# Optimization experiments

Hardware: AMD Instinct MI355X
Metric: run time of the kernel (lower is better)

## Reference

```python
"""Hybrid decoder trunk: 4 post-norm (DeepNorm) layers. Each layer is a macaron
half-step SwiGLU FFN, then one token mixer chosen by layer index mod 3
(0: native sparse attention, 1: HGRN2 gated linear recurrence, 2: sliding-window
GQA with attention sinks), then a second half-step SwiGLU FFN. Every mixer is causal.
Input x: (BATCH, SEQ, D_MODEL) float32. Output: (BATCH, SEQ, D_MODEL).
"""
import math
import jax, jax.numpy as jnp
from jax import lax
import numpy as np

D_MODEL = 1024
BATCH = 8
SEQ = 4096
DEPTH = 4

N_MIXERS = 3
REL_BUCKETS = 32
REL_EXACT = REL_BUCKETS // 2
REL_MAX_DIST = 128
ATTN_HEADS = 16
HEAD_DIM = D_MODEL // ATTN_HEADS
NSA_KV_HEADS = 4
NSA_QPG = ATTN_HEADS // NSA_KV_HEADS
CMP_STRIDE = 16
CMP_LEN = 2 * CMP_STRIDE
CMP_HIDDEN = 2 * HEAD_DIM
SEL_BLOCK = 64
SEL_COUNT = 16
NSA_WINDOW = 512
NSA_QBLOCK = 64
NSA_IN = ATTN_HEADS * HEAD_DIM + 6 * NSA_KV_HEADS * HEAD_DIM + 3 * ATTN_HEADS
HGRN_HEADS = 8
HGRN_KDIM = D_MODEL // HGRN_HEADS
HGRN_VDIM = D_MODEL // HGRN_HEADS
HGRN_CHUNK = 64
SWA_KV_HEADS = 2
SWA_QPG = ATTN_HEADS // SWA_KV_HEADS
SWA_WINDOW = 128
SWA_BLOCK = SWA_WINDOW
SWA_IN = ATTN_HEADS * HEAD_DIM + 2 * SWA_KV_HEADS * HEAD_DIM
D_FF = 2816
LN_EPS = 1e-5
RMS_EPS = 1e-6
NEG_INF = -1e30
N_NSA = len(range(0, DEPTH, N_MIXERS))
N_HGRN = len(range(1, DEPTH, N_MIXERS))
N_SWA = len(range(2, DEPTH, N_MIXERS))


F32 = jnp.float32


def _layer_norm(x, g, b):
    xf = x.astype(F32)
    mu = jnp.mean(xf, axis=-1, keepdims=True)
    xc = xf - mu
    var = jnp.mean(xc * xc, axis=-1, keepdims=True)
    return (xc * lax.rsqrt(var + LN_EPS) * g.astype(F32) + b.astype(F32)).astype(x.dtype)


def _swiglu(x, w_gate, w_up, w_down):
    return (jax.nn.silu(x @ w_gate) * (x @ w_up)) @ w_down


def _t5_bucket(dist):
    n = jnp.maximum(dist, 0)
    nf = jnp.maximum(n, 1).astype(F32)
    large = REL_EXACT + (jnp.log(nf / REL_EXACT) / math.log(REL_MAX_DIST / REL_EXACT)
                         * (REL_BUCKETS - REL_EXACT)).astype(jnp.int32)
    return jnp.where(n < REL_EXACT, n, jnp.minimum(large, REL_BUCKETS - 1))


def _rel_bias(table, dist):
    return jnp.moveaxis(table[_t5_bucket(dist)], -1, 0).astype(F32)


def _masked_softmax(logits, valid):
    p = jax.nn.softmax(jnp.where(valid, logits.astype(F32), NEG_INF), axis=-1)
    return jnp.where(valid, p, 0.0)


def _lower_bounds(lb_param):
    sm = jax.nn.softmax(lb_param.astype(F32), axis=0)
    return jnp.cumsum(sm, axis=0) - sm[0]


def _nsa(x, w_in, w_out, cmp_pos, cmp_w1, cmp_w2, rel_bias):
    B, T, _ = x.shape
    dt = x.dtype
    G, Q, Dh = NSA_KV_HEADS, NSA_QPG, HEAD_DIM
    n_cmp = T // CMP_STRIDE - 1
    n_blk = T // SEL_BLOCK
    n_sel = min(SEL_COUNT, n_blk)
    n_qb = T // NSA_QBLOCK
    scale = Dh ** -0.5
    kvw = G * Dh
    h = x @ w_in
    sizes = [ATTN_HEADS * Dh] + [kvw] * 6
    q, k_c, v_c, k_s, v_s, k_w, v_w, gate = jnp.split(h, np.cumsum(sizes).tolist(), axis=-1)

    def heads(z):
        return z.reshape(B, T, G, Dh)

    def compress(z, pos, w1, w2):
        ch = heads(z).reshape(B, T // CMP_STRIDE, CMP_STRIDE, G, Dh)
        blk = jnp.concatenate([ch[:, :-1], ch[:, 1:]], axis=2) + pos[:, None, :]
        hid = jax.nn.gelu(jnp.einsum('bnlgd,lde->bnge', blk, w1))
        return jnp.einsum('bnge,ed->bgnd', hid, w2)

    kc = compress(k_c, cmp_pos[0], cmp_w1[0], cmp_w2[0])
    vc = compress(v_c, cmp_pos[1], cmp_w1[1], cmp_w2[1])
    cmp_end = CMP_STRIDE * jnp.arange(n_cmp, dtype=jnp.int32) + CMP_LEN - 1
    ci = np.arange(n_cmp)[:, None]
    bj = np.arange(n_blk)[None, :]
    overlap = jnp.asarray(((CMP_STRIDE * ci < SEL_BLOCK * (bj + 1)) &
                           (CMP_STRIDE * ci + CMP_LEN > SEL_BLOCK * bj)).astype(np.float32))

    def sel_blocks(z):
        return heads(z).reshape(B, n_blk, SEL_BLOCK, G, Dh).transpose(0, 3, 1, 2, 4)

    ks, vs = sel_blocks(k_s), sel_blocks(v_s)

    def win_keys(z):
        return jnp.pad(heads(z).transpose(0, 2, 1, 3), ((0, 0), (0, 0), (NSA_WINDOW, 0), (0, 0)))

    kw, vw = win_keys(k_w), win_keys(v_w)
    q_blocks = q.reshape(B, n_qb, NSA_QBLOCK, G, Q, Dh).transpose(1, 0, 3, 4, 2, 5)
    g_blocks = jax.nn.sigmoid(gate.astype(F32)).reshape(B, n_qb, NSA_QBLOCK, G, Q, 3).transpose(1, 0, 3, 4, 2, 5)
    bi = jnp.arange(B)[:, None, None, None]
    gi = jnp.arange(G)[None, :, None, None]
    tab_g = rel_bias.reshape(REL_BUCKETS, G, Q).transpose(1, 0, 2)
    blk_ids = jnp.arange(n_blk, dtype=jnp.int32)
    tok_in_blk = jnp.arange(SEL_BLOCK, dtype=jnp.int32)
    win_off = jnp.arange(NSA_WINDOW + NSA_QBLOCK, dtype=jnp.int32)

    def block(args):
        qb, gb, qi = args
        t = qi * NSA_QBLOCK + jnp.arange(NSA_QBLOCK, dtype=jnp.int32)
        d_c = t[:, None] - cmp_end[None, :]
        l_c = (jnp.einsum('bgqtd,bgnd->bgqtn', qb, kc).astype(F32) * scale
               + _rel_bias(rel_bias, d_c).reshape(G, Q, NSA_QBLOCK, n_cmp))
        p_c = _masked_softmax(l_c, d_c >= 0)
        o_c = jnp.einsum('bgqtn,bgnd->bgqtd', p_c.astype(dt), vc)
        imp = jnp.einsum('bgqtn,nj->bgtj', p_c, overlap)
        cur = (t // SEL_BLOCK)[:, None]
        forced = (blk_ids == 0) | (blk_ids == cur) | (blk_ids == cur - 1)
        imp = jnp.where(blk_ids > cur, -1e9, jnp.where(forced, 1e9, imp))
        _, idx = lax.top_k(imp, n_sel)
        k_g = ks[bi, gi, idx].reshape(B, G, NSA_QBLOCK, n_sel * SEL_BLOCK, Dh)
        v_g = vs[bi, gi, idx].reshape(B, G, NSA_QBLOCK, n_sel * SEL_BLOCK, Dh)
        pos = (idx[..., None] * SEL_BLOCK + tok_in_blk).reshape(B, G, NSA_QBLOCK, n_sel * SEL_BLOCK)
        d_s = t[:, None] - pos
        b_s = tab_g[gi, _t5_bucket(d_s)].transpose(0, 1, 4, 2, 3).astype(F32)
        l_s = jnp.einsum('bgqtd,bgtsd->bgqts', qb, k_g).astype(F32) * scale + b_s
        p_s = _masked_softmax(l_s, (d_s >= 0)[:, :, None])
        o_s = jnp.einsum('bgqts,bgtsd->bgqtd', p_s.astype(dt), v_g)
        start = qi * NSA_QBLOCK
        k_wb = lax.dynamic_slice_in_dim(kw, start, NSA_WINDOW + NSA_QBLOCK, axis=2)
        v_wb = lax.dynamic_slice_in_dim(vw, start, NSA_WINDOW + NSA_QBLOCK, axis=2)
        s_abs = start - NSA_WINDOW + win_off
        d_w = t[:, None] - s_abs[None, :]
        valid_w = (d_w >= 0) & (d_w < NSA_WINDOW) & (s_abs >= 0)[None, :]
        l_w = (jnp.einsum('bgqtd,bgsd->bgqts', qb, k_wb).astype(F32) * scale
               + _rel_bias(rel_bias, d_w).reshape(G, Q, NSA_QBLOCK, NSA_WINDOW + NSA_QBLOCK))
        p_w = _masked_softmax(l_w, valid_w)
        o_w = jnp.einsum('bgqts,bgsd->bgqtd', p_w.astype(dt), v_wb)
        return (gb[..., 0:1] * o_c + gb[..., 1:2] * o_s + gb[..., 2:3] * o_w).astype(dt)

    o = lax.map(block, (q_blocks, g_blocks, jnp.arange(n_qb, dtype=jnp.int32)))
    o = o.transpose(1, 0, 4, 2, 3, 5).reshape(B, T, D_MODEL)
    return o @ w_out


def _hgrn2(x, w_in, w_out, norm_gain, lb):
    B, T, _ = x.shape
    H, K, V, C = HGRN_HEADS, HGRN_KDIM, HGRN_VDIM, HGRN_CHUNK
    n_ch = T // C
    h = (x @ w_in).astype(F32)
    zq, zf, zi, zg = jnp.split(h, 4, axis=-1)
    lbf = lb.astype(F32)
    q = jax.nn.silu(zq)
    log_f = jnp.logaddexp(jnp.log(lbf), jnp.log1p(-lbf) + jax.nn.log_sigmoid(zf))
    k = (1.0 - lbf) * jax.nn.sigmoid(-zf)

    def chunks(z, d):
        return z.reshape(B, n_ch, C, H, d).transpose(1, 0, 3, 2, 4)

    causal = jnp.tril(jnp.ones((C, C), dtype=bool))[None, None, :, :, None]

    def step(S, inp):
        qc, kc, vc, gc = inp
        bcum = jnp.cumsum(gc, axis=2)
        o_inter = jnp.einsum('bhck,bhkv->bhcv', qc * jnp.exp(bcum), S)
        diff = jnp.where(causal, bcum[:, :, :, None, :] - bcum[:, :, None, :, :], -jnp.inf)
        a = jnp.einsum('bhtk,bhsk,bhtsk->bhts', qc, kc, jnp.exp(diff))
        o_intra = jnp.einsum('bhts,bhsv->bhtv', a, vc)
        b_last = bcum[:, :, -1]
        S_new = (jnp.exp(b_last)[..., None] * S
                 + jnp.einsum('bhsk,bhsv->bhkv', kc * jnp.exp(b_last[:, :, None] - bcum), vc))
        return S_new, o_inter + o_intra

    S0 = jnp.zeros((B, H, K, V), F32)
    _, o = lax.scan(step, S0, (chunks(q, K), chunks(k, K), chunks(zi, V), chunks(log_f, K)))
    o = o.transpose(1, 0, 3, 2, 4).reshape(B, T, H, V)
    o = o * lax.rsqrt(jnp.mean(o * o, axis=-1, keepdims=True) + RMS_EPS) * norm_gain.astype(F32)
    o = o * jax.nn.silu(zg.reshape(B, T, H, V))
    return o.reshape(B, T, D_MODEL).astype(x.dtype) @ w_out


def _swa(x, w_in, w_out, sinks, rel_bias):
    B, T, _ = x.shape
    nb = T // SWA_BLOCK
    Kv, Q, Dh, L = SWA_KV_HEADS, SWA_QPG, HEAD_DIM, SWA_BLOCK
    scale = Dh ** -0.5
    h = x @ w_in
    q, k, v = jnp.split(h, [ATTN_HEADS * Dh, ATTN_HEADS * Dh + Kv * Dh], axis=-1)
    q = q.reshape(B, nb, L, Kv, Q, Dh)

    def band(z):
        z = jnp.pad(z.reshape(B, T, Kv, Dh), ((0, 0), (L, 0), (0, 0), (0, 0))).reshape(B, nb + 1, L, Kv, Dh)
        return jnp.concatenate([z[:, :-1], z[:, 1:]], axis=2)

    kb, vb = band(k), band(v)
    tl = jnp.arange(L, dtype=jnp.int32)
    sl = jnp.arange(2 * L, dtype=jnp.int32)
    dist = tl[:, None] + L - sl[None, :]
    bias = _rel_bias(rel_bias, dist).reshape(Kv, Q, L, 2 * L)
    abs_s = jnp.arange(nb, dtype=jnp.int32)[:, None] * L - L + sl[None, :]
    valid = ((dist >= 0) & (dist < SWA_WINDOW))[None] & (abs_s >= 0)[:, None, :]
    logits = jnp.einsum('bntgqd,bnsgd->bngqts', q, kb).astype(F32) * scale + bias
    logits = jnp.where(valid[None, :, None, None], logits, NEG_INF)
    sink = sinks.astype(F32).reshape(Kv, Q)[None, None, :, :, None, None]
    m = jnp.maximum(jnp.max(logits, axis=-1, keepdims=True), sink)
    e = jnp.exp(logits - m)
    p = e / (jnp.sum(e, axis=-1, keepdims=True) + jnp.exp(sink - m))
    o = jnp.einsum('bngqts,bnsgd->bntgqd', p.astype(x.dtype), vb).reshape(B, T, D_MODEL)
    return o @ w_out


def setup_inputs(seed: int = 0) -> dict:
    key = jax.random.key(seed)
    ks = jax.random.split(key, 22)
    beta = (8.0 * DEPTH) ** -0.25
    D = D_MODEL

    def nrm(k, shape, scale):
        return jax.random.normal(k, shape, F32) * scale

    return {
        'x': nrm(ks[0], (BATCH, SEQ, D), 1.0),
        'rel_bias': nrm(ks[1], (REL_BUCKETS, ATTN_HEADS), 0.5),
        'ln_gain': 1.0 + nrm(ks[2], (DEPTH, 3, D), 0.02),
        'ln_bias': nrm(ks[3], (DEPTH, 3, D), 0.02),
        'ffn1_w_gate': nrm(ks[4], (DEPTH, D, D_FF), D ** -0.5),
        'ffn1_w_up': nrm(ks[5], (DEPTH, D, D_FF), D ** -0.5),
        'ffn1_w_down': nrm(ks[6], (DEPTH, D_FF, D), beta * D_FF ** -0.5),
        'ffn2_w_gate': nrm(ks[7], (DEPTH, D, D_FF), D ** -0.5),
        'ffn2_w_up': nrm(ks[8], (DEPTH, D, D_FF), D ** -0.5),
        'ffn2_w_down': nrm(ks[9], (DEPTH, D_FF, D), beta * D_FF ** -0.5),
        'nsa_w_in': nrm(ks[10], (N_NSA, D, NSA_IN), D ** -0.5),
        'nsa_w_out': nrm(ks[11], (N_NSA, D, D), beta * D ** -0.5),
        'nsa_cmp_pos': nrm(ks[12], (N_NSA, 2, CMP_LEN, HEAD_DIM), 0.1),
        'nsa_cmp_w1': nrm(ks[13], (N_NSA, 2, CMP_LEN, HEAD_DIM, CMP_HIDDEN), (CMP_LEN * HEAD_DIM) ** -0.5),
        'nsa_cmp_w2': nrm(ks[14], (N_NSA, 2, CMP_HIDDEN, HEAD_DIM), CMP_HIDDEN ** -0.5),
        'hgrn_w_in': nrm(ks[15], (N_HGRN, D, 4 * D), D ** -0.5),
        'hgrn_w_out': nrm(ks[16], (N_HGRN, D, D), beta * D ** -0.5),
        'hgrn_norm_gain': 1.0 + nrm(ks[17], (N_HGRN, HGRN_VDIM), 0.02),
        'hgrn_lb': nrm(ks[18], (DEPTH, D), 1.0),
        'swa_w_in': nrm(ks[19], (N_SWA, D, SWA_IN), D ** -0.5),
        'swa_w_out': nrm(ks[20], (N_SWA, D, D), beta * D ** -0.5),
        'swa_sinks': nrm(ks[21], (N_SWA, ATTN_HEADS), 0.5),
    }


def reference(x, rel_bias, ln_gain, ln_bias, ffn1_w_gate, ffn1_w_up, ffn1_w_down,
              ffn2_w_gate, ffn2_w_up, ffn2_w_down, nsa_w_in, nsa_w_out, nsa_cmp_pos,
              nsa_cmp_w1, nsa_cmp_w2, hgrn_w_in, hgrn_w_out, hgrn_norm_gain, hgrn_lb,
              swa_w_in, swa_w_out, swa_sinks):
    alpha = (2.0 * DEPTH) ** 0.25
    lbs = _lower_bounds(hgrn_lb)
    for i in range(DEPTH):
        x = _layer_norm(alpha * x + 0.5 * _swiglu(x, ffn1_w_gate[i], ffn1_w_up[i], ffn1_w_down[i]),
                        ln_gain[i, 0], ln_bias[i, 0])
        kind, slot = i % N_MIXERS, i // N_MIXERS
        if kind == 0:
            y = _nsa(x, nsa_w_in[slot], nsa_w_out[slot], nsa_cmp_pos[slot], nsa_cmp_w1[slot],
                     nsa_cmp_w2[slot], rel_bias)
        elif kind == 1:
            y = _hgrn2(x, hgrn_w_in[slot], hgrn_w_out[slot], hgrn_norm_gain[slot], lbs[i])
        else:
            y = _swa(x, swa_w_in[slot], swa_w_out[slot], swa_sinks[slot], rel_bias)
        x = _layer_norm(alpha * x + y, ln_gain[i, 1], ln_bias[i, 1])
        x = _layer_norm(alpha * x + 0.5 * _swiglu(x, ffn2_w_gate[i], ffn2_w_up[i], ffn2_w_down[i]),
                        ln_gain[i, 2], ln_bias[i, 2])
    return x
```

## Files before the change

### kernel.hip

```cpp
#include <hip/hip_runtime.h>
#include <hip/hip_cooperative_groups.h>
#include <cstdio>
namespace cg = cooperative_groups;

typedef unsigned short bf16_t;
typedef short bf16x8 __attribute__((ext_vector_type(8)));
typedef short s16x4 __attribute__((ext_vector_type(4)));
typedef float f32x4 __attribute__((ext_vector_type(4)));
typedef float f32x16 __attribute__((ext_vector_type(16)));
typedef unsigned u32x2 __attribute__((ext_vector_type(2)));
typedef unsigned u32x4 __attribute__((ext_vector_type(4)));
#define LAS __attribute__((address_space(3)))
#define DI __device__ __forceinline__

constexpr int MTOK = 32768, DM = 1024, DFF = 2816, SEQ = 4096, NB = 8;
constexpr float ALPHA = 1.681792830507429f;
constexpr size_t MiB = 1ull << 20;
constexpr size_t W_GU1 = 0, W_D1 = 11534336, W_GU2 = 17301504, W_D2 = 28835840, W_IN = 34603008, W_OUT = 42991616,
                 W_W1T = 45088768, W_W2T = 46137344, W_C = 46170112;
constexpr size_t C_GU1 = W_C, C_GU2 = C_GU1 + 2 * 5632 * 4, C_IN = C_GU2 + 2 * 5632 * 4, C_POSB = C_IN + 2 * 4096 * 4,
                 C_LBV = C_POSB + 2 * 256 * 4, C_BTAB = C_LBV + 1024 * 4, C_END = C_BTAB + 16 * 132 * 4;
constexpr size_t WS_TB = 48 * MiB, WS_BIG = 112 * MiB, WS_O = 432 * MiB, WS_MISC = 496 * MiB;
constexpr size_t WS_STATS = WS_MISC, WS_SUMSQ = WS_STATS + 3 * MiB, WS_KC = WS_SUMSQ + 1 * MiB, WS_VC = WS_KC + 1 * MiB, WS_BAR = WS_VC + 1 * MiB, WS_END = WS_BAR + 16384;
static_assert(C_END <= 48 * MiB, "weights region");
constexpr int LDS_BYTES = 144 * 1024;

struct P {
  const float *x, *rel_bias, *ln_gain, *ln_bias, *f1g, *f1u, *f1d, *f2g, *f2u, *f2d, *nsa_win, *nsa_wout, *nsa_pos, *nsa_w1, *nsa_w2,
      *hg_win, *hg_wout, *hg_gain, *hg_lb, *swa_win, *swa_wout, *swa_sinks;
  float* out; unsigned char* ws;
  int rep_nsa, rep_conv, rep_cmp, rep_misc, rep_down, rep_hg;
};

DI unsigned pk2(float a, float b) { typedef __bf16 bf2 __attribute__((ext_vector_type(2))); bf2 v; v[0] = (__bf16)a; v[1] = (__bf16)b; return __builtin_bit_cast(unsigned, v); }
DI bf16_t f2bf(float a) { return __builtin_bit_cast(unsigned short, (__bf16)a); }
DI float bf2f(bf16_t v) { return __uint_as_float(((unsigned)v) << 16); }
DI int lane_id_() { int l; asm volatile("v_mbcnt_lo_u32_b32 %0, -1, 0\n\tv_mbcnt_hi_u32_b32 %0, -1, %0" : "=v"(l)); return l; }
DI float sigmoidf_(float v) { return __builtin_amdgcn_rcpf(1.0f + __builtin_amdgcn_exp2f(-1.4426950408889634f * v)); }


#define XB_TMO      128
#define XB_XCNT(j)  (256  + 64 * (j))
#define XB_XSUB(j)  (1280 + 64 * (j))
#define XB_XGEN(j)  (2304 + 64 * (j))
#define XB_TOP      3328
#define XB_TOPGEN   3392
#define XCD_BAR_WORDS 3456
#define XB_SPIN_CAP (1u << 20)
DI unsigned xb_ld(unsigned* p)              { return __hip_atomic_load(p, __ATOMIC_RELAXED, __HIP_MEMORY_SCOPE_AGENT); }
DI unsigned xb_add(unsigned* p, unsigned v) { return __hip_atomic_fetch_add(p, v, __ATOMIC_RELAXED, __HIP_MEMORY_SCOPE_AGENT); }
DI unsigned xb_xcc_id() { return (unsigned)__builtin_amdgcn_s_getreg((3 << 11) | 20) & 0xFu; }
#define XB_SPIN(cond, bar) do { unsigned _sp = 0; while (cond) { __builtin_amdgcn_s_sleep(1); \
    if ((++_sp & 255u) == 0u) { if (xb_ld(&(bar)[XB_TMO])) break; if (_sp > XB_SPIN_CAP) { atomicAdd(&(bar)[XB_TMO], 1u); break; } } } } while (0)
struct XcdBarrier { unsigned* bar; unsigned x; volatile LAS unsigned* st; };
DI XcdBarrier xcd_barrier_post(int wv, unsigned* bar, volatile LAS unsigned* st) {
  XcdBarrier b; b.bar = bar; b.x = xb_xcc_id(); b.st = st;
  if (wv == 0 && lane_id_() == 0) (void)xb_add(&bar[XB_XCNT(b.x)], 1u);
  return b;
}
DI void xcd_barrier_complete(unsigned* bar, unsigned x, unsigned& nloc, unsigned& nx) {
  const unsigned G = gridDim.x * gridDim.y * gridDim.z;
  unsigned sum, cnt, mine, sp = 0u;
  for (;;) {
    sum = 0u; cnt = 0u; mine = 0u;
#pragma unroll 1
    for (unsigned j = 0; j < 16; ++j) { const unsigned c = xb_ld(&bar[XB_XCNT(j)]); sum += c; cnt += (c > 0u) ? 1u : 0u; mine = (j == x) ? c : mine; }
    if (sum == G) break;
    __builtin_amdgcn_s_sleep(1);
    if ((++sp & 255u) == 0u) { if (xb_ld(&bar[XB_TMO])) break; if (sp > XB_SPIN_CAP) { atomicAdd(&bar[XB_TMO], 1u); break; } }
  }
  nloc = mine > 0u ? mine : 1u; nx = cnt > 0u ? cnt : 1u;
}
DI void xcd_barrier(int wv, const XcdBarrier& b) {
  asm volatile("s_waitcnt vmcnt(0)" ::: "memory");
  __syncthreads();
  if (wv == 0 && lane_id_() == 0) {
    unsigned* bar = b.bar;
    __builtin_amdgcn_s_waitcnt(0);
    unsigned nloc = b.st[0], nx = b.st[1];
    if (nloc == 0u) { xcd_barrier_complete(bar, b.x, nloc, nx); b.st[0] = nloc; b.st[1] = nx; }
    const unsigned old = xb_add(&bar[XB_XSUB(b.x)], 1u);
    const unsigned gen = old / nloc;
    if (old + 1u == (gen + 1u) * nloc) {
      __builtin_amdgcn_fence(__ATOMIC_RELEASE, "agent");
      asm volatile("s_waitcnt vmcnt(0)" ::: "memory");
      const unsigned og = xb_add(&bar[XB_TOP], 1u);
      const unsigned tg = og / nx;
      if (og + 1u == (tg + 1u) * nx) xb_add(&bar[XB_TOPGEN], 1u);
      else XB_SPIN(xb_ld(&bar[XB_TOPGEN]) == tg, bar);
      __builtin_amdgcn_fence(__ATOMIC_ACQUIRE, "agent");
      xb_add(&bar[XB_XGEN(b.x)], 1u);
      asm volatile("s_waitcnt vmcnt(0)" ::: "memory");
    } else {
      XB_SPIN(xb_ld(&bar[XB_XGEN(b.x)]) == gen, bar);
      __builtin_amdgcn_fence(__ATOMIC_ACQUIRE, "agent");
      asm volatile("s_waitcnt vmcnt(0)" ::: "memory");
    }
  }
  __syncthreads();
}

namespace pg8 {
constexpr int BM = 256, BK = 64, HALF = 128, HTB = HALF * BK * 2, STAGE_BYTES = 8 * HTB, NXCD = 8, WGM = 8;
DI int lds_byte(int r, int c) { const int st = (r >> 4) * 2 + (c >> 5), rr = r & 15, cc = c & 31, ob = rr * 64 + cc * 2; return st * 1024 + (ob ^ (((ob >> 9) & 1) << 5)); }
DI void stage_rc(int b, int& R, int& C) { const int st = b / 1024, sb = b % 1024, swz = sb ^ (((sb >> 9) & 1) << 5); R = (st >> 1) * 16 + swz / 64; C = (st & 1) * 32 + (swz % 64) / 2; }
struct Unit { int pm, pn; };
struct Gemm { const bf16_t* A; const bf16_t* Bt; int M, N, K; };
struct StaticOrder {
  int nM, nN, nwg, G, c;
  DI void init(int M, int N, int G_, int c_) { nM = M / BM; nN = N / BM; nwg = nM * nN; G = G_; c = c_; }
  DI bool next(int i, Unit& u) const {
    const long L = (long)i * G + c; if (L >= nwg) return false;
    int wgid = (int)L; { const int q = nwg / NXCD, r = nwg % NXCD, xcd = wgid % NXCD, off = wgid / NXCD; wgid = (xcd < r ? xcd * (q + 1) : r * (q + 1) + (xcd - r) * q) + off; }
    const int nig = WGM * nN, gid = wgid / nig, fm = gid * WGM, gsz = (nM - fm) < WGM ? (nM - fm) : WGM;
    u.pm = fm + ((wgid % nig) % gsz); u.pn = (wgid % nig) / gsz; return true;
  }
};
template <class Epi>
DI void gemm_phase(int wv, LAS unsigned char* lds, const Gemm g, const StaticOrder& S, const Epi& E) {
  int tid_ = wv * 64 + lane_id_(); asm volatile("" : "+v"(tid_)); const int tid = tid_, wid = __builtin_amdgcn_readfirstlane(tid >> 6), lane = tid & 63, wr = wid >> 2, wc = wid & 3, fr = lane & 15, fq = lane >> 4;
  const int K = g.K, nt = K / BK;
  unsigned voffA[2];
#pragma unroll
  for (int i = 0; i < 2; ++i) { int R, C; stage_rc(tid * 16 + i * 8192, R, C); voffA[i] = (unsigned)(R * K + C) * 2u; }
  const size_t kstep = (size_t)(BK * 2), hstep = (size_t)HALF * K * 2, tstep = 2 * hstep;
  const unsigned ldsw = (unsigned)wid * 1024u;
  const int aoff = lds_byte(wr * 64 + fr, fq * 8), boff = lds_byte(wc * 32 + fr, fq * 8);
#define PG8_SA(b, h) (((b) * 2 + (h)) * HTB)
#define PG8_SB(b, h) ((4 + (b) * 2 + (h)) * HTB)
#define PG8_STAGE(bufoff, gbase, voff) do { _Pragma("unroll") for (int _i = 0; _i < 2; ++_i) \
    __builtin_amdgcn_global_load_lds((const unsigned*)((const char*)(gbase) + (voff)[_i]), (LAS unsigned*)(lds + (bufoff) + ldsw + _i * 8192), 16, 0, 0); } while (0)
#define PG8_LDA(dst, b, h) do { _Pragma("unroll") for (int m = 0; m < 4; ++m) _Pragma("unroll") for (int k = 0; k < 2; ++k) dst[m][k] = *(const LAS bf16x8*)(lds + PG8_SA(b, h) + aoff + m * 2048 + k * 1024); } while (0)
#define PG8_LDB(dst, b, h) do { _Pragma("unroll") for (int n = 0; n < 2; ++n) _Pragma("unroll") for (int k = 0; k < 2; ++k) dst[n][k] = *(const LAS bf16x8*)(lds + PG8_SB(b, h) + boff + n * 2048 + k * 1024); } while (0)
#define PG8_MMA(ai, bj, At, Bt) do { __builtin_amdgcn_s_setprio(1); _Pragma("unroll") for (int m = 0; m < 4; ++m) _Pragma("unroll") for (int n = 0; n < 2; ++n) _Pragma("unroll") for (int k = 0; k < 2; ++k) \
    acc[ai][bj][m][n] = __builtin_amdgcn_mfma_f32_16x16x32_bf16(Bt[n][k], At[m][k], acc[ai][bj][m][n], 0, 0, 0); __builtin_amdgcn_s_setprio(0); } while (0)
#define PG8_WAIT_V(n) asm volatile("s_waitcnt vmcnt(" #n ")" ::: "memory")
#define PG8_WAIT_L(n) asm volatile("s_waitcnt lgkmcnt(" #n ")" ::: "memory")
#define PG8_BAR __builtin_amdgcn_s_barrier()
#define PG8_SCHED __builtin_amdgcn_sched_barrier(0)
  Unit cur, nxt; int ui = 0;
  if (!S.next(0, cur)) return;
  f32x4 acc[2][2][4][2];
#pragma unroll
  for (int a = 0; a < 2; ++a)
#pragma unroll
    for (int b = 0; b < 2; ++b)
#pragma unroll
      for (int m = 0; m < 4; ++m)
#pragma unroll
        for (int n = 0; n < 2; ++n) acc[a][b][m][n] = (f32x4){0.f, 0.f, 0.f, 0.f};
  bf16x8 At[4][2], B0[2][2], B1[2][2];
  const char* cA = (const char*)g.A + (size_t)cur.pm * tstep; const char* cB = (const char*)g.Bt + (size_t)cur.pn * tstep;
  PG8_STAGE(PG8_SB(0, 0), cB, voffA); PG8_STAGE(PG8_SA(0, 0), cA, voffA); PG8_STAGE(PG8_SB(0, 1), cB + hstep, voffA); PG8_STAGE(PG8_SA(0, 1), cA + hstep, voffA);
  if (wr == 1) PG8_BAR;
  PG8_WAIT_V(4); PG8_BAR;
  PG8_STAGE(PG8_SB(1, 0), cB + kstep, voffA); PG8_STAGE(PG8_SA(1, 0), cA + kstep, voffA); PG8_STAGE(PG8_SB(1, 1), cB + hstep + kstep, voffA);
  PG8_WAIT_V(6); PG8_BAR;
  for (;;) {
    const bool has_next = S.next(ui + 1, nxt);
    const char* nA = has_next ? (const char*)g.A + (size_t)nxt.pm * tstep : cA; const char* nB = has_next ? (const char*)g.Bt + (size_t)nxt.pn * tstep : cB;
    for (int t = 0; t < nt; t += 2) {
      const bool last = (t == nt - 2);
      const char* a1 = cA + (size_t)(t + 1) * kstep;
      const char* a2 = last ? nA : cA + (size_t)(t + 2) * kstep; const char* b2 = last ? nB : cB + (size_t)(t + 2) * kstep;
      const char* a3 = a2 + kstep; const char* b3 = b2 + kstep;
      PG8_LDB(B0, 0, 0); PG8_SCHED; PG8_LDA(At, 0, 0); PG8_STAGE(PG8_SA(1, 1), a1 + hstep, voffA);
      PG8_WAIT_L(8); PG8_BAR; PG8_WAIT_L(0); PG8_MMA(0, 0, At, B0); PG8_BAR; PG8_SCHED;
      PG8_LDB(B1, 0, 1); PG8_STAGE(PG8_SB(0, 0), b2, voffA);
      PG8_BAR; PG8_WAIT_L(0); PG8_MMA(0, 1, At, B1); PG8_BAR;
      PG8_LDA(At, 0, 1); PG8_STAGE(PG8_SA(0, 0), a2, voffA);
      PG8_BAR; PG8_WAIT_L(0); PG8_MMA(1, 0, At, B0); PG8_BAR; PG8_SCHED;
      PG8_STAGE(PG8_SB(0, 1), b2 + hstep, voffA);
      PG8_WAIT_V(6); PG8_BAR; PG8_MMA(1, 1, At, B1); PG8_BAR;
      PG8_LDB(B0, 1, 0); PG8_SCHED; PG8_LDA(At, 1, 0); PG8_STAGE(PG8_SA(0, 1), a2 + hstep, voffA);
      PG8_WAIT_L(8); PG8_BAR; PG8_WAIT_L(0); PG8_MMA(0, 0, At, B0); PG8_BAR; PG8_SCHED;
      PG8_LDB(B1, 1, 1); PG8_STAGE(PG8_SB(1, 0), b3, voffA);
      PG8_BAR; PG8_WAIT_L(0); PG8_MMA(0, 1, At, B1); PG8_BAR;
      PG8_LDA(At, 1, 1); PG8_STAGE(PG8_SA(1, 0), a3, voffA);
      PG8_BAR; PG8_WAIT_L(0); PG8_MMA(1, 0, At, B0); PG8_BAR; PG8_SCHED;
      PG8_STAGE(PG8_SB(1, 1), b3 + hstep, voffA);
      PG8_WAIT_V(6); PG8_BAR; PG8_MMA(1, 1, At, B1); PG8_BAR;
    }
    E(acc, cur, wr, wc, fr, fq);
    if (!has_next) break;
#pragma unroll
    for (int a = 0; a < 2; ++a)
#pragma unroll
      for (int b = 0; b < 2; ++b)
#pragma unroll
        for (int m = 0; m < 4; ++m)
#pragma unroll
          for (int n = 0; n < 2; ++n) acc[a][b][m][n] = (f32x4){0.f, 0.f, 0.f, 0.f};
    cur = nxt; cA = nA; cB = nB; ++ui;
  }
  PG8_WAIT_V(0);
  if (wr == 0) PG8_BAR;
  PG8_BAR;
}
}
DI void row_affine(const float* stats, int row, float& a, float& bb, float& mu, float& rstd) {
  if (stats) { const float s = stats[2 * row], ss = stats[2 * row + 1]; mu = s * (1.0f / 1024.0f); const float var = fmaxf(ss * (1.0f / 1024.0f) - mu * mu, 0.f); rstd = rsqrtf(var + 1e-5f); a = rstd; bb = -rstd * mu; }
  else { a = 1.f; bb = 0.f; mu = 0.f; rstd = 1.f; }
}
struct EpiUp {
  bf16_t* H; const float* stats; const float* c1; const float* c2;
  DI void operator()(const f32x4 (&acc)[2][2][4][2], const pg8::Unit& u, int wr, int wc, int fr, int fq) const {
    const int colg = u.pn * 256 + wc * 32 + 8 * fq, hcol = u.pn * 128 + wc * 32 + 8 * fq;
    f32x4 c1g[2], c2g[2], c1u[2], c2u[2];
#pragma unroll
    for (int n = 0; n < 2; ++n) { c1g[n] = *(const f32x4*)(c1 + colg + 4 * n); c2g[n] = *(const f32x4*)(c2 + colg + 4 * n); c1u[n] = *(const f32x4*)(c1 + colg + 128 + 4 * n); c2u[n] = *(const f32x4*)(c2 + colg + 128 + 4 * n); }
#pragma unroll
    for (int ai = 0; ai < 2; ++ai)
#pragma unroll
      for (int m = 0; m < 4; ++m) {
        const int row = u.pm * 256 + ai * 128 + wr * 64 + m * 16 + fr; float a, bb, mu, rstd; row_affine(stats, row, a, bb, mu, rstd);
        u32x4 w;
#pragma unroll
        for (int n = 0; n < 2; ++n) {
          const f32x4 gv = acc[ai][0][m][n] * a + c1g[n] * bb + c2g[n], uv = acc[ai][1][m][n] * a + c1u[n] * bb + c2u[n];
          float h[4];
#pragma unroll
          for (int j = 0; j < 4; ++j) h[j] = gv[j] * sigmoidf_(gv[j]) * uv[j];
          w[2 * n] = pk2(h[0], h[1]); w[2 * n + 1] = pk2(h[2], h[3]);
        }
        *(u32x4*)(H + (size_t)row * DFF + hcol) = w;
        asm volatile("" ::: "memory");
      }
  }
};
struct EpiRes {
  float* T; const float* Tin; const float* stats_prev; const float* g; const float* b; float* stats_new; bf16_t* tb; float scale;
  DI void operator()(const f32x4 (&acc)[2][2][4][2], const pg8::Unit& u, int wr, int wc, int fr, int fq) const {
    const int col0 = u.pn * 256 + wc * 32 + 8 * fq;
    f32x4 gv[2][2], bv[2][2];
#pragma unroll
    for (int bj = 0; bj < 2; ++bj)
#pragma unroll
      for (int n = 0; n < 2; ++n) { gv[bj][n] = *(const f32x4*)(g + col0 + bj * 128 + 4 * n); bv[bj][n] = *(const f32x4*)(b + col0 + bj * 128 + 4 * n); }
#pragma unroll
    for (int ai = 0; ai < 2; ++ai)
#pragma unroll
      for (int m = 0; m < 4; ++m) {
        const int row = u.pm * 256 + ai * 128 + wr * 64 + m * 16 + fr; float a, bb, mu, rstd; row_affine(stats_prev, row, a, bb, mu, rstd);
        float rs = 0.f, rq = 0.f;
#pragma unroll
        for (int bj = 0; bj < 2; ++bj) {
          u32x4 w;
#pragma unroll
          for (int n = 0; n < 2; ++n) {
            const size_t off = (size_t)row * DM + col0 + bj * 128 + 4 * n;
            f32x4 tp = *(const f32x4*)(Tin + off);
            if (stats_prev) tp = (tp - mu) * rstd * gv[bj][n] + bv[bj][n];
            const f32x4 tn = tp * ALPHA + acc[ai][bj][m][n] * scale;
            *(f32x4*)(T + off) = tn;
            w[2 * n] = pk2(tn[0], tn[1]); w[2 * n + 1] = pk2(tn[2], tn[3]);
            rs += tn[0] + tn[1] + tn[2] + tn[3]; rq += tn[0] * tn[0] + tn[1] * tn[1] + tn[2] * tn[2] + tn[3] * tn[3];
          }
          *(u32x4*)(tb + (size_t)row * DM + col0 + bj * 128) = w;
        }
        rs += __shfl_xor(rs, 16); rs += __shfl_xor(rs, 32); rq += __shfl_xor(rq, 16); rq += __shfl_xor(rq, 32);
        if (fq == 0) { atomicAdd(stats_new + 2 * row, rs); atomicAdd(stats_new + 2 * row + 1, rq); }
        asm volatile("" ::: "memory");
      }
  }
};
struct EpiIn {
  int mode; bf16_t* h; int ld; const float* stats; const float* c1; const float* c2; const float* lbv;
  bf16_t *hq, *hk, *hv, *hg; _Float16* hlf;
  template <int SECT>
  DI void body(const f32x4 (&acc)[2][2][4][2], const pg8::Unit& u, int wr, int wc, int fr, int fq) const {
    const int col0 = u.pn * 256 + wc * 32 + 8 * fq;
#pragma unroll
    for (int ai = 0; ai < 2; ++ai)
#pragma unroll
      for (int m = 0; m < 4; ++m) {
        const int row = u.pm * 256 + ai * 128 + wr * 64 + m * 16 + fr; float a, bb, mu, rstd; row_affine(stats, row, a, bb, mu, rstd);
#pragma unroll
        for (int bj = 0; bj < 2; ++bj) {
          const int col = col0 + bj * 128;
          f32x4 v[2];
#pragma unroll
          for (int n = 0; n < 2; ++n) v[n] = acc[ai][bj][m][n] * a + (*(const f32x4*)(c1 + col + 4 * n)) * bb + *(const f32x4*)(c2 + col + 4 * n);
          if (SECT < 0) { u32x4 w; w[0] = pk2(v[0][0], v[0][1]); w[1] = pk2(v[0][2], v[0][3]); w[2] = pk2(v[1][0], v[1][1]); w[3] = pk2(v[1][2], v[1][3]); *(u32x4*)(h + (size_t)row * ld + col) = w; }
          else {
            const int cc = col & 1023; const size_t off = (size_t)row * 1024 + cc;
            if (SECT == 0 || SECT == 3) { u32x4 w;
#pragma unroll
              for (int n = 0; n < 2; ++n) { w[2 * n] = pk2(v[n][0] * sigmoidf_(v[n][0]), v[n][1] * sigmoidf_(v[n][1])); w[2 * n + 1] = pk2(v[n][2] * sigmoidf_(v[n][2]), v[n][3] * sigmoidf_(v[n][3])); }
              *(u32x4*)((SECT == 0 ? hq : hg) + off) = w; }
            else if (SECT == 1) {
              typedef _Float16 h8 __attribute__((ext_vector_type(8))); h8 lf; u32x4 w;
#pragma unroll
              for (int n = 0; n < 2; ++n) { const f32x4 lb = *(const f32x4*)(lbv + cc + 4 * n); float kk[4];
#pragma unroll
                for (int j = 0; j < 4; ++j) { kk[j] = (1.0f - lb[j]) * __builtin_amdgcn_rcpf(1.0f + __builtin_amdgcn_exp2f(1.4426950408889634f * v[n][j])); lf[4 * n + j] = (_Float16)__logf(1.0f - kk[j]); }
                w[2 * n] = pk2(kk[0], kk[1]); w[2 * n + 1] = pk2(kk[2], kk[3]); }
              *(u32x4*)(hk + off) = w; *(h8*)(hlf + off) = lf;
            }
            else { u32x4 w; w[0] = pk2(v[0][0], v[0][1]); w[1] = pk2(v[0][2], v[0][3]); w[2] = pk2(v[1][0], v[1][1]); w[3] = pk2(v[1][2], v[1][3]); *(u32x4*)(hv + off) = w; }
          }
        }
        asm volatile("" ::: "memory");
      }
  }
  DI void operator()(const f32x4 (&acc)[2][2][4][2], const pg8::Unit& u, int wr, int wc, int fr, int fq) const {
    if (mode == 0) body<-1>(acc, u, wr, wc, fr, fq);
    else { const int sect = u.pn >> 2;
      if (sect == 0) body<0>(acc, u, wr, wc, fr, fq); else if (sect == 1) body<1>(acc, u, wr, wc, fr, fq); else if (sect == 2) body<2>(acc, u, wr, wc, fr, fq); else body<3>(acc, u, wr, wc, fr, fq); }
  }
};

DI void conv_strip(int wv, LAS unsigned char* lds, const float* src, int ldn, int K, int n0, int nvalid, bf16_t* dst, int dstrow0, const float* g, const float* b, float* c1, float* c2, bool perm = true) {
  LAS bf16_t* tile = (LAS bf16_t*)lds;
  LAS float* red = (LAS float*)(lds + 64 * 72 * 2);
  int tid_ = wv * 64 + lane_id_(); asm volatile("" : "+v"(tid_)); const int tid = tid_, kr = tid >> 4, nc = (tid & 15) * 4;
  const bool colok = (n0 + nc) < nvalid;
  float s1[4] = {0.f, 0.f, 0.f, 0.f}, s2[4] = {0.f, 0.f, 0.f, 0.f};
  for (int k0 = 0; k0 < K; k0 += 64) {
    f32x4 w[2];
#pragma unroll
    for (int rr = 0; rr < 2; ++rr) { const int k = k0 + kr + rr * 32; w[rr] = colok ? *(const f32x4*)(src + (size_t)k * ldn + n0 + nc) : (f32x4){0.f, 0.f, 0.f, 0.f}; }
    __syncthreads();
#pragma unroll
    for (int rr = 0; rr < 2; ++rr) { const int k = k0 + kr + rr * 32; const float gk = g ? g[k] : 1.0f, bk = b ? b[k] : 0.0f;
#pragma unroll
      for (int j = 0; j < 4; ++j) { const bf16_t v = f2bf(w[rr][j] * gk); tile[(nc + j) * 72 + kr + rr * 32] = v; s1[j] += bf2f(v); s2[j] += bk * w[rr][j]; } }
    __syncthreads();
    { const int n = tid >> 3, kc = (tid & 7) * 8; const int cc = n & 31, slot = (n & 32) + (perm ? 16 * ((cc >> 2) & 1) + 4 * (cc >> 3) + (cc & 3) : cc);
      *(u32x4*)(dst + (size_t)(dstrow0 + slot) * K + k0 + kc) = *(const LAS u32x4*)(tile + n * 72 + kc); }
  }
  if (c1) {
    __syncthreads();
#pragma unroll
    for (int j = 0; j < 4; ++j) { red[kr * 64 + nc + j] = s1[j]; red[2048 + kr * 64 + nc + j] = s2[j]; }
    __syncthreads();
    if (tid < 128) { const int n = tid & 63, which = tid >> 6; float s = 0.f; for (int i = 0; i < 32; ++i) s += red[which * 2048 + i * 64 + n]; (which ? c2 : c1)[dstrow0 + n] = s; }
  }
  __syncthreads();
}

DI void convert_phase(int wv, const P& p, int L, LAS unsigned char* lds) {
  const int kind = L % 3, slot = L / 3;
  const int nin = kind == 0 ? 44 : (kind == 1 ? 64 : 20);
  const int njobs = 208 + nin + 16 + (kind == 0 ? 6 : 0);
  unsigned char* ws = p.ws;
  for (int j = blockIdx.x; j < njobs; j += gridDim.x) {
    if (j < 208) {
      const int f = j / 104, jj = j % 104;
      const float* lg = p.ln_gain + (size_t)(L * 3 + (f == 0 ? -1 : 1)) * DM; const float* lbias = p.ln_bias + (size_t)(L * 3 + (f == 0 ? -1 : 1)) * DM;
      const bool fold = !(L == 0 && f == 0);
      float* cbase = (float*)(ws + (f == 0 ? C_GU1 : C_GU2));
      if (jj < 88) {
        const int up = jj / 44, s = jj % 44, n0 = s * 64;
        const float* src = (f == 0 ? (up ? p.f1u : p.f1g) : (up ? p.f2u : p.f2g)) + (size_t)L * DM * DFF;
        conv_strip(wv, lds, src, DFF, DM, n0, DFF, (bf16_t*)(ws + (f == 0 ? W_GU1 : W_GU2)), (n0 >> 7) * 256 + (n0 & 127) + up * 128, fold ? lg : nullptr, fold ? lbias : nullptr, cbase, cbase + 5632);
      } else {
        const int s = jj - 88;
        const float* src = (f == 0 ? p.f1d : p.f2d) + (size_t)L * DFF * DM;
        conv_strip(wv, lds, src, DM, DFF, s * 64, DM, (bf16_t*)(ws + (f == 0 ? W_D1 : W_D2)), s * 64, nullptr, nullptr, nullptr, nullptr);
      }
    } else if (j < 208 + nin) {
      const int s = j - 208; const float* lg = p.ln_gain + (size_t)(L * 3) * DM; const float* lbias = p.ln_bias + (size_t)(L * 3) * DM;
      const float* src = kind == 0 ? p.nsa_win + (size_t)slot * DM * 2608 : (kind == 1 ? p.hg_win + (size_t)slot * DM * 4096 : p.swa_win + (size_t)slot * DM * 1280);
      const int ldn = kind == 0 ? 2608 : (kind == 1 ? 4096 : 1280);
      float* cbase = (float*)(ws + C_IN);
      conv_strip(wv, lds, src, ldn, DM, s * 64, ldn, (bf16_t*)(ws + W_IN), s * 64, lg, lbias, cbase, cbase + 4096);
    } else if (j < 208 + nin + 16) {
      const int s = j - 208 - nin;
      const float* src = kind == 0 ? p.nsa_wout + (size_t)slot * DM * DM : (kind == 1 ? p.hg_wout + (size_t)slot * DM * DM : p.swa_wout + (size_t)slot * DM * DM);
      conv_strip(wv, lds, src, DM, DM, s * 64, DM, (bf16_t*)(ws + W_OUT), s * 64, nullptr, nullptr, nullptr, nullptr);
    } else {
      const int s = j - 208 - nin - 16;
      if (s < 4) { const int kv = s >> 1, st = s & 1; float* pb = (float*)(ws + C_POSB) + kv * 256;
        conv_strip(wv, lds, p.nsa_w1 + ((size_t)slot * 2 + kv) * 2048 * 128, 128, 2048, st * 64, 128, (bf16_t*)(ws + W_W1T) + (size_t)kv * 128 * 2048, st * 64, nullptr, p.nsa_pos + ((size_t)slot * 2 + kv) * 2048, pb + 128, pb, false); }
      else { const int kv = s - 4; conv_strip(wv, lds, p.nsa_w2 + ((size_t)slot * 2 + kv) * 128 * 64, 64, 128, 0, 64, (bf16_t*)(ws + W_W2T) + (size_t)kv * 64 * 128, 0, nullptr, nullptr, nullptr, nullptr, false); }
    }
  }
}

DI void init_phase(int wv, const P& p) {
  int tid_ = wv * 64 + lane_id_(); asm volatile("" : "+v"(tid_)); const size_t gtid = (size_t)blockIdx.x * 512 + tid_, gsz = (size_t)gridDim.x * 512;
  for (size_t i = gtid; i < (4 * MiB) / 16; i += gsz) ((f32x4*)(p.ws + WS_STATS))[i] = (f32x4){0.f, 0.f, 0.f, 0.f};
  for (size_t i = gtid; i < (size_t)MTOK * DM / 4; i += gsz) { const f32x4 v = ((const f32x4*)p.x)[i]; u32x2 w; w.x = pk2(v[0], v[1]); w.y = pk2(v[2], v[3]); ((u32x2*)(p.ws + WS_TB))[i] = w; }
  if (gtid < 16 * 132) { const int hd = (int)gtid / 132, d = (int)gtid % 132; int bk;
    if (d < 16) bk = d; else { const float v = logf((float)d / 16.0f) / 2.0794415416798357f * 16.0f; bk = 16 + (int)v; if (bk > 31 || d >= 128) bk = 31; }
    ((float*)(p.ws + C_BTAB))[gtid] = p.rel_bias[bk * 16 + hd]; }
  if (gtid < 1024) { const float a0 = p.hg_lb[gtid], a1 = p.hg_lb[1024 + gtid], a2 = p.hg_lb[2048 + gtid], a3 = p.hg_lb[3072 + gtid];
    const float mx = fmaxf(fmaxf(a0, a1), fmaxf(a2, a3)); const float e0 = expf(a0 - mx), e1 = expf(a1 - mx), e2 = expf(a2 - mx), e3 = expf(a3 - mx);
    ((float*)(p.ws + C_LBV))[gtid] = e1 / (e0 + e1 + e2 + e3); }
}

DI void final_ln(int wv, const P& p, const float* stats, const float* g, const float* b) {
  int tid_ = wv * 64 + lane_id_(); asm volatile("" : "+v"(tid_)); const size_t gtid = (size_t)blockIdx.x * 512 + tid_, gsz = (size_t)gridDim.x * 512;
  for (size_t i = gtid; i < (size_t)MTOK * DM / 4; i += gsz) {
    const int row = (int)(i >> 8), c = (int)(i & 255) * 4; float a, bb, mu, rstd; row_affine(stats, row, a, bb, mu, rstd);
    const f32x4 v = ((const f32x4*)p.out)[i]; ((f32x4*)p.out)[i] = (v - mu) * rstd * (*(const f32x4*)(g + c)) + *(const f32x4*)(b + c);
  }
}
#define MFMA32(a, b, c) __builtin_amdgcn_mfma_f32_32x32x16_bf16((a), (b), (c), 0, 0, 0)
#define MFMA16(a, b, c) __builtin_amdgcn_mfma_f32_16x16x32_bf16((a), (b), (c), 0, 0, 0)
DI int crow(int reg, int h) { return (reg & 3) + 8 * (reg >> 2) + 4 * h; }
constexpr int KS_STRIDE = 72;

struct KVRegs { u32x4 k; bf16x8 v; };
DI void kv_load(KVRegs& r, const bf16_t* kg, const bf16_t* vg, size_t ldg, int tid) {
  asm volatile("" : "+v"(tid));
  const int key = tid >> 3, d8 = (tid & 7) * 8;
  r.k = *(const u32x4*)(kg + (size_t)key * ldg + d8); r.v = *(const bf16x8*)(vg + (size_t)key * ldg + d8);
}
DI void kv_store(const KVRegs& r, LAS bf16_t* Ks, LAS bf16_t* Vt, int vstride, int vcol0, int tid) {
  asm volatile("" : "+v"(tid));
  const int key = tid >> 3, d8 = (tid & 7) * 8;
  *(LAS u32x4*)(Ks + key * KS_STRIDE + d8) = r.k;
#pragma unroll
  for (int i = 0; i < 8; ++i) Vt[(d8 + i) * vstride + vcol0 + key] = (bf16_t)r.v[i];
}
DI void attn_scores(const LAS bf16_t* Ks, const bf16x8 (&qf)[4], int r, int h, f32x16 (&s)[2]) {
#pragma unroll
  for (int sub = 0; sub < 2; ++sub) {
    f32x16 a;
#pragma unroll
    for (int i = 0; i < 16; ++i) a[i] = 0.f;
#pragma unroll
    for (int ks = 0; ks < 4; ++ks) { const bf16x8 kf = *(const LAS bf16x8*)(Ks + (sub * 32 + r) * KS_STRIDE + ks * 16 + 8 * h); a = MFMA32(kf, qf[ks], a); }
    s[sub] = a;
  }
}
constexpr float QK_SCALE2 = 0.125f * 1.4426950408889634f;
DI void attn_logits(f32x16 (&s)[2], int t, int tw, int nt, int h, int base, int stride, int dmax, bool ok, const LAS float* btl) {
  const int dmin = tw - (base + 63 * stride), dmaxw = tw + nt - 1 - base;
  const bool far = dmin >= 128, interior = dmin >= 0 && dmaxw < dmax;
  const float bfar = btl[128];
  if (far && interior) {
#pragma unroll
    for (int sub = 0; sub < 2; ++sub)
#pragma unroll
      for (int reg = 0; reg < 16; ++reg) s[sub][reg] = ok ? s[sub][reg] * QK_SCALE2 + bfar : -1e30f;
  } else {
#pragma unroll
    for (int sub = 0; sub < 2; ++sub)
#pragma unroll
      for (int reg = 0; reg < 16; ++reg) {
        const int kk = sub * 32 + crow(reg, h); const int d = t - (base + kk * stride);
        const bool valid = (d >= 0) && (d < dmax) && ok;
        float bias; if (far) bias = bfar; else { const int di = d < 0 ? 0 : (d > 128 ? 128 : d); bias = btl[di]; }
        s[sub][reg] = valid ? s[sub][reg] * QK_SCALE2 + bias : -1e30f;
      }
  }
}
DI void attn_pv(const LAS bf16_t* Vt, int vstride, const f32x16 (&p)[2], f32x16 (&O)[2], int r, int h) {
#pragma unroll
  for (int sub = 0; sub < 2; ++sub)
#pragma unroll
    for (int s2 = 0; s2 < 2; ++s2) {
      u32x4 pp;
#pragma unroll
      for (int j = 0; j < 4; ++j) pp[j] = pk2(p[sub][8 * s2 + 2 * j], p[sub][8 * s2 + 2 * j + 1]);
      const bf16x8 pf = __builtin_bit_cast(bf16x8, pp);
#pragma unroll
      for (int dt = 0; dt < 2; ++dt) {
        const LAS bf16_t* vp = Vt + (dt * 32 + r) * vstride + sub * 32 + 16 * s2 + 4 * h;
        const s16x4 lo = *(const LAS s16x4*)vp, hi = *(const LAS s16x4*)(vp + 8);
        const bf16x8 vf = __builtin_shufflevector(lo, hi, 0, 1, 2, 3, 4, 5, 6, 7);
        O[dt] = MFMA32(vf, pf, O[dt]);
      }
    }
}
template <bool WITH_O>
DI void attn_online(f32x16 (&s)[2], float& m, float& l, f32x16 (&O)[2]) {
  float mx = -1e30f;
#pragma unroll
  for (int sub = 0; sub < 2; ++sub)
#pragma unroll
    for (int reg = 0; reg < 16; ++reg) mx = fmaxf(mx, s[sub][reg]);
  mx = fmaxf(mx, __shfl_xor(mx, 32));
  const float mn = fmaxf(m, mx);
  const bool grow = mn > m;
  float ls = 0.f;
#pragma unroll
  for (int sub = 0; sub < 2; ++sub)
#pragma unroll
    for (int reg = 0; reg < 16; ++reg) { const float e = __builtin_amdgcn_exp2f(s[sub][reg] - mn); s[sub][reg] = e; ls += e; }
  if (__any(grow)) {
    const float al = __builtin_amdgcn_exp2f(m - mn); m = mn;
    l = l * al + ls;
    if (WITH_O) {
#pragma unroll
      for (int dt = 0; dt < 2; ++dt)
#pragma unroll
        for (int reg = 0; reg < 16; ++reg) O[dt][reg] *= al;
    }
  } else l += ls;
}
DI void attn_tile(const LAS bf16_t* Ks, const LAS bf16_t* Vt, int vstride, const bf16x8 (&qf)[4], f32x16 (&O)[2], float& m, float& l,
                  int t, int tw, int nt, int r, int h, int base, int stride, int dmax, bool ok, const LAS float* btl) {
  f32x16 s[2];
  attn_scores(Ks, qf, r, h, s);
  attn_logits(s, t, tw, nt, h, base, stride, dmax, ok, btl);
  attn_online<true>(s, m, l, O);
  attn_pv(Vt, vstride, s, O, r, h);
}
DI void zero_o(f32x16 (&O)[2]) {
#pragma unroll
  for (int dt = 0; dt < 2; ++dt)
#pragma unroll
    for (int reg = 0; reg < 16; ++reg) O[dt][reg] = 0.f;
}

DI void nsa_compress_phase(int wv, const P& p, LAS unsigned char* lds) {
  const bf16_t* hb = (const bf16_t*)(p.ws + WS_BIG); const int ld = 2816;
  int tid_ = wv * 64 + lane_id_(); asm volatile("" : "+v"(tid_)); const int tid = tid_, wid = wv, lane = tid & 63, fr = lane & 15, fq = lane >> 4;
  const int pw = wid & 3, half = wid >> 2;
  LAS bf16_t* hid = (LAS bf16_t*)lds + pw * 16 * 136;
  LAS f32x4* part = (LAS f32x4*)(lds + 32768) + pw * 8 * 64;
  for (int base = blockIdx.x * 4; base < 1024; base += gridDim.x * 4) {
    const int task = base + pw;
    const int kv = task >> 9, b = (task >> 6) & 7, g = (task >> 4) & 3, n0 = (task & 15) * 16;
    const bf16_t* w1t = (const bf16_t*)(p.ws + W_W1T) + (size_t)kv * 128 * 2048; const bf16_t* w2t = (const bf16_t*)(p.ws + W_W2T) + (size_t)kv * 64 * 128;
    const float* posb = (const float*)(p.ws + C_POSB) + kv * 256;
    const int colb = 1024 + kv * 256 + g * 64;
    int n = n0 + fr; if (n > 254) n = 254;
    f32x4 acc[8];
#pragma unroll
    for (int i = 0; i < 8; ++i) acc[i] = (f32x4){0.f, 0.f, 0.f, 0.f};
#pragma unroll 2
    for (int l = 16 * half; l < 16 * half + 16; ++l) {
#pragma unroll
      for (int dk = 0; dk < 2; ++dk) {
        const bf16x8 af = *(const bf16x8*)(hb + (size_t)(b * SEQ + 16 * n + l) * ld + colb + dk * 32 + fq * 8);
#pragma unroll
        for (int nt = 0; nt < 8; ++nt) { const bf16x8 bfr = *(const bf16x8*)(w1t + (size_t)(nt * 16 + fr) * 2048 + l * 64 + dk * 32 + fq * 8); acc[nt] = MFMA16(af, bfr, acc[nt]); }
      }
    }
    if (half) {
#pragma unroll
      for (int nt = 0; nt < 8; ++nt) part[nt * 64 + lane] = acc[nt];
    }
    __syncthreads();
    if (!half) {
#pragma unroll
      for (int nt = 0; nt < 8; ++nt) { const float pbv = posb[nt * 16 + fr]; const f32x4 o2 = part[nt * 64 + lane];
#pragma unroll
        for (int j = 0; j < 4; ++j) { const float v = acc[nt][j] + o2[j] + pbv; const float u = 0.7978845608028654f * (v + 0.044715f * v * v * v); const float th = 1.0f - 2.0f * __builtin_amdgcn_rcpf(1.0f + __expf(2.0f * u));
          hid[(4 * fq + j) * 136 + nt * 16 + fr] = f2bf(0.5f * v * (1.0f + th)); } }
    }
    __syncthreads();
    if (!half) {
      f32x4 o[4];
#pragma unroll
      for (int i = 0; i < 4; ++i) o[i] = (f32x4){0.f, 0.f, 0.f, 0.f};
#pragma unroll
      for (int ks = 0; ks < 4; ++ks) { const bf16x8 af = *(const LAS bf16x8*)(hid + fr * 136 + ks * 32 + fq * 8);
#pragma unroll
        for (int nt = 0; nt < 4; ++nt) { const bf16x8 bfr = *(const bf16x8*)(w2t + (size_t)(nt * 16 + fr) * 128 + ks * 32 + fq * 8); o[nt] = MFMA16(af, bfr, o[nt]); } }
      bf16_t* dst = (bf16_t*)(p.ws + (kv ? WS_VC : WS_KC)) + (size_t)((b * 4 + g) * 256) * 64;
#pragma unroll
      for (int nt = 0; nt < 4; ++nt)
#pragma unroll
        for (int j = 0; j < 4; ++j) { const int nn = n0 + 4 * fq + j; dst[(size_t)nn * 64 + nt * 16 + fr] = nn > 254 ? (bf16_t)0 : f2bf(o[nt][j]); }
    }
    __syncthreads();
  }
}

DI void nsa_attn_phase(int wv, const P& p, LAS unsigned char* lds) {
  const bf16_t* hb = (const bf16_t*)(p.ws + WS_BIG); const int ld = 2816;
  bf16_t* ob = (bf16_t*)(p.ws + WS_O);
  LAS bf16_t* KsB[2] = {(LAS bf16_t*)lds, (LAS bf16_t*)(lds + 17920)}; LAS bf16_t* VtB[2] = {(LAS bf16_t*)(lds + 9216), (LAS bf16_t*)(lds + 17920 + 9216)};
  LAS bf16_t* KC = (LAS bf16_t*)(lds + 35840); LAS bf16_t* VCT = (LAS bf16_t*)(lds + 72704);
  LAS float* OUTL = (LAS float*)(lds + 35840);
  LAS float* G4s = (LAS float*)(lds + 105984); LAS float* Lsm = (LAS float*)(lds + 122368); LAS float* BT = (LAS float*)(lds + 138752);
  LAS unsigned* SELM = (LAS unsigned*)(lds + 140864); LAS unsigned* UNI = (LAS unsigned*)(lds + 141376);
  for (int it = blockIdx.x; it < 2048; it += gridDim.x) {
    int tid_ = wv * 64 + lane_id_(); asm volatile("" : "+v"(tid_)); const int tid = tid_, wid = wv, lane = tid & 63, r = lane & 31, h = lane >> 5, tl = r >> 2, hd = r & 3;
    const int c = it & 255, ii = it >> 8, bg = c >> 3, b = bg >> 2, g = bg & 3, j8 = c & 7;
    const int qi = (ii & 1) ? (16 * (ii >> 1) + 15 - j8) : (16 * (ii >> 1) + j8);
    const int t0 = 64 * qi, tw = t0 + 8 * wid, t = tw + tl, head = g * 4 + hd;
    const int nct = (4 * qi + 2) / 64 + 1;
    __syncthreads();
    { KVRegs ka, kb; const bf16_t* kcg = (const bf16_t*)(p.ws + WS_KC) + (size_t)((b * 4 + g) * 256) * 64; const bf16_t* vcg = (const bf16_t*)(p.ws + WS_VC) + (size_t)((b * 4 + g) * 256) * 64;
      kv_load(ka, kcg, vcg, 64, tid); if (nct > 1) kv_load(kb, kcg + 64 * 64, vcg + 64 * 64, 64, tid);
      kv_store(ka, KC, VCT, 260, 0, tid); if (nct > 1) kv_store(kb, KC + 64 * KS_STRIDE, VCT, 260, 64, tid);
      if (nct > 2) { kv_load(ka, kcg + 128 * 64, vcg + 128 * 64, 64, tid); if (nct > 3) kv_load(kb, kcg + 192 * 64, vcg + 192 * 64, 64, tid);
        kv_store(ka, KC + 128 * KS_STRIDE, VCT, 260, 128, tid); if (nct > 3) kv_store(kb, KC + 192 * KS_STRIDE, VCT, 260, 192, tid); } }
    for (int i = tid; i < 4 * 132; i += 512) BT[i] = ((const float*)(p.ws + C_BTAB))[g * 4 * 132 + i] * 1.4426950408889634f;
    if (tid < 128) SELM[tid] = 0u; if (tid < 2) UNI[tid] = 0u;
    bf16x8 qf[4];
#pragma unroll
    for (int ks = 0; ks < 4; ++ks) qf[ks] = *(const bf16x8*)(hb + (size_t)(b * SEQ + t) * ld + head * 64 + ks * 16 + 8 * h);
    const size_t rowoff = (size_t)(b * SEQ + t) * ld;
    const float gc = sigmoidf_(bf2f(hb[rowoff + 2560 + head * 3 + 0])), gs = sigmoidf_(bf2f(hb[rowoff + 2560 + head * 3 + 1])), gw = sigmoidf_(bf2f(hb[rowoff + 2560 + head * 3 + 2]));
    const LAS float* btl = BT + hd * 132;
    KVRegs kvr; { const size_t go = (size_t)(b * SEQ) * ld + g * 64; kv_load(kvr, hb + go + 1536, hb + go + 1792, ld, tid); }
    __syncthreads();
    f32x16 O[2];
    float m = -1e30f, l = 0.f;
#pragma unroll 1
    for (int tile = 0; tile < nct; ++tile) { f32x16 s[2]; attn_scores(KC + tile * 64 * KS_STRIDE, qf, r, h, s); attn_logits(s, t, tw, 8, h, 16 * (tile * 64) + 31, 16, 0x7fffffff, true, btl); attn_online<false>(s, m, l, O); }
    { const float lt = l + __shfl_xor(l, 32); const float inv = (m > -1e29f && lt > 0.f) ? 1.0f / lt : 0.f;
      zero_o(O);
#pragma unroll 1
      for (int tile = 0; tile < nct; ++tile) {
        f32x16 s[2]; attn_scores(KC + tile * 64 * KS_STRIDE, qf, r, h, s); attn_logits(s, t, tw, 8, h, 16 * (tile * 64) + 31, 16, 0x7fffffff, true, btl);
        LAS float* gp = G4s + (8 * wid + tl) * 64 + 16 * tile + h; asm volatile("" : "+v"(gp));
#pragma unroll
        for (int sub = 0; sub < 2; ++sub) {
#pragma unroll
          for (int reg = 0; reg < 16; ++reg) { const float v = s[sub][reg]; s[sub][reg] = v > -1e29f ? __builtin_amdgcn_exp2f(v - m) * inv : 0.f; }
#pragma unroll
          for (int lg = 0; lg < 4; ++lg) { float G = s[sub][4 * lg] + s[sub][4 * lg + 1] + s[sub][4 * lg + 2] + s[sub][4 * lg + 3], Lv = s[sub][4 * lg + 3];
            G += __shfl_xor(G, 1); G += __shfl_xor(G, 2); Lv += __shfl_xor(Lv, 1); Lv += __shfl_xor(Lv, 2);
            if (hd == 0) { gp[8 * sub + 2 * lg] = G; gp[4096 + 8 * sub + 2 * lg] = Lv; } }
        }
        attn_pv(VCT + tile * 64, 260, s, O, r, h);
      }
    }
    __syncthreads();
#pragma unroll
    for (int dt = 0; dt < 2; ++dt)
#pragma unroll
      for (int reg = 0; reg < 16; ++reg) OUTL[(dt * 16 + reg) * 512 + tid] = gc * O[dt][reg];
    if (qi < 16) { const unsigned long long full = (qi == 63) ? ~0ull : ((1ull << (qi + 1)) - 1ull);
      int tsel = tid; asm volatile("" : "+v"(tsel));
      if (tsel < 64) { SELM[2 * tsel] = (unsigned)full; SELM[2 * tsel + 1] = (unsigned)(full >> 32); } if (tsel == 0) { UNI[0] = (unsigned)full; UNI[1] = (unsigned)(full >> 32); } }
    else {
      int tsel = tid; asm volatile("" : "+v"(tsel));
      const int tok = tsel >> 3, jj = tsel & 7, hiJ = qi - 2;
#pragma unroll
      for (int e = 0; e < 8; ++e) { const int j = jj * 8 + e; if (j >= 1 && j <= hiJ) G4s[tok * 64 + j] += Lsm[tok * 64 + j - 1]; }
      __syncthreads();
      float mine[8]; int cnt[8];
#pragma unroll
      for (int e = 0; e < 8; ++e) { const int j = jj * 8 + e; mine[e] = (j >= 1 && j <= hiJ) ? G4s[tok * 64 + j] : 0.f; cnt[e] = 0; }
      for (int j2 = 1; j2 <= hiJ; ++j2) { const float v = G4s[tok * 64 + j2];
#pragma unroll
        for (int e = 0; e < 8; ++e) { const int j = jj * 8 + e; cnt[e] += (v > mine[e] || (v == mine[e] && j2 < j)) ? 1 : 0; } }
      unsigned long long bits = 0ull;
#pragma unroll
      for (int e = 0; e < 8; ++e) { const int j = jj * 8 + e; if (j >= 1 && j <= hiJ && cnt[e] < 13) bits |= 1ull << j; }
      if (jj == 0) bits |= 1ull | (1ull << qi) | (1ull << (qi - 1));
      const unsigned blo = (unsigned)bits, bhi = (unsigned)(bits >> 32);
      if (blo) { atomicOr((unsigned*)&SELM[2 * tok], blo); atomicOr((unsigned*)&UNI[0], blo); }
      if (bhi) { atomicOr((unsigned*)&SELM[2 * tok + 1], bhi); atomicOr((unsigned*)&UNI[1], bhi); }
    }
    __syncthreads();
    int buf = 0;
    { const unsigned long long selm = (unsigned long long)SELM[2 * (8 * wid + tl)] | ((unsigned long long)SELM[2 * (8 * wid + tl) + 1] << 32);
      unsigned long long rem = (unsigned long long)UNI[0] | ((unsigned long long)UNI[1] << 32);
      m = -1e30f; l = 0.f; zero_o(O);
      const int jw0 = qi > 8 ? qi - 8 : 0;
#pragma unroll 1
      while (rem) {
        const int j = __builtin_ctzll(rem); rem &= rem - 1ull;
        kv_store(kvr, KsB[buf], VtB[buf], 68, 0, tid);
        __syncthreads();
        { const bool more = rem != 0ull; const int jn = more ? __builtin_ctzll(rem) : jw0;
          const size_t go = (size_t)(b * SEQ + jn * 64) * ld + g * 64; kv_load(kvr, hb + go + (more ? 1536 : 2048), hb + go + (more ? 1792 : 2304), ld, tid); }
        attn_tile(KsB[buf], VtB[buf], 68, qf, O, m, l, t, tw, 8, r, h, j * 64, 1, 0x7fffffff, ((selm >> j) & 1ull) != 0ull, btl);
        buf ^= 1;
      }
      const float lt = l + __shfl_xor(l, 32); const float sc = lt > 0.f ? gs / lt : 0.f;
#pragma unroll
      for (int dt = 0; dt < 2; ++dt)
#pragma unroll
        for (int reg = 0; reg < 16; ++reg) OUTL[(dt * 16 + reg) * 512 + tid] += sc * O[dt][reg];
    }
    { m = -1e30f; l = 0.f; zero_o(O);
#pragma unroll 1
      for (int j = (qi > 8 ? qi - 8 : 0); j <= qi; ++j) {
        kv_store(kvr, KsB[buf], VtB[buf], 68, 0, tid);
        __syncthreads();
        if (j < qi) { const size_t go = (size_t)(b * SEQ + (j + 1) * 64) * ld + g * 64; kv_load(kvr, hb + go + 2048, hb + go + 2304, ld, tid); }
        attn_tile(KsB[buf], VtB[buf], 68, qf, O, m, l, t, tw, 8, r, h, j * 64, 1, 512, true, btl);
        buf ^= 1;
      }
      const float lt = l + __shfl_xor(l, 32); const float sc = lt > 0.f ? gw / lt : 0.f;
#pragma unroll
      for (int dt = 0; dt < 2; ++dt)
#pragma unroll
        for (int reg = 0; reg < 16; ++reg) O[dt][reg] = OUTL[(dt * 16 + reg) * 512 + tid] + sc * O[dt][reg];
    }
    bf16_t* op = ob + (size_t)(b * SEQ + t) * DM + head * 64;
#pragma unroll
    for (int dt = 0; dt < 2; ++dt)
#pragma unroll
      for (int i4 = 0; i4 < 4; ++i4) { u32x2 w; w.x = pk2(O[dt][4 * i4], O[dt][4 * i4 + 1]); w.y = pk2(O[dt][4 * i4 + 2], O[dt][4 * i4 + 3]); *(u32x2*)(op + dt * 32 + 8 * i4 + 4 * h) = w; }
  }
}

DI void swa_attn_phase(int wv, const P& p, int slot, LAS unsigned char* lds) {
  const bf16_t* hb = (const bf16_t*)(p.ws + WS_BIG); const int ld = 1280;
  bf16_t* ob = (bf16_t*)(p.ws + WS_O);
  LAS bf16_t* KsB[2] = {(LAS bf16_t*)lds, (LAS bf16_t*)(lds + 17920)}; LAS bf16_t* VtB[2] = {(LAS bf16_t*)(lds + 9216), (LAS bf16_t*)(lds + 17920 + 9216)};
  LAS float* BT = (LAS float*)(lds + 35840);
  int tid_ = wv * 64 + lane_id_(); asm volatile("" : "+v"(tid_)); const int tid = tid_, wid = tid >> 6, lane = tid & 63, r = lane & 31, h = lane >> 5, tl = r >> 3, hd = r & 7;
  int buf = 0;
  for (int it = blockIdx.x; it < 2048; it += gridDim.x) {
    const int b = it >> 8, kv = (it >> 7) & 1, t0 = (it & 127) * 32;
    const int tw = t0 + 4 * wid, t = tw + tl, head = kv * 8 + hd;
    const int lo = t0 - 127, first = lo <= 0 ? 0 : (lo >> 6), last = (t0 + 31) >> 6;
    KVRegs kvr; { const size_t go = (size_t)(b * SEQ + first * 64) * ld + kv * 64; kv_load(kvr, hb + go + 1024, hb + go + 1152, ld, tid); }
    __syncthreads();
    for (int i = tid; i < 8 * 132; i += 512) BT[i] = ((const float*)(p.ws + C_BTAB))[kv * 8 * 132 + i] * 1.4426950408889634f;
    const size_t rowoff = (size_t)(b * SEQ + t) * ld;
    bf16x8 qf[4];
#pragma unroll
    for (int ks = 0; ks < 4; ++ks) qf[ks] = *(const bf16x8*)(hb + rowoff + head * 64 + ks * 16 + 8 * h);
    const LAS float* btl = BT + hd * 132;
    float m = p.swa_sinks[slot * 16 + head] * 1.4426950408889634f, l = (h == 0) ? 1.0f : 0.0f;
    f32x16 O[2]; zero_o(O);
#pragma unroll 1
    for (int j = first; j <= last; ++j) {
      kv_store(kvr, KsB[buf], VtB[buf], 68, 0, tid);
      __syncthreads();
      if (j < last) { const size_t go = (size_t)(b * SEQ + (j + 1) * 64) * ld + kv * 64; kv_load(kvr, hb + go + 1024, hb + go + 1152, ld, tid); }
      attn_tile(KsB[buf], VtB[buf], 68, qf, O, m, l, t, tw, 4, r, h, j * 64, 1, 128, true, btl);
      buf ^= 1;
    }
    const float lt = l + __shfl_xor(l, 32); const float sc = 1.0f / lt;
    bf16_t* op = ob + (size_t)(b * SEQ + t) * DM + head * 64;
#pragma unroll
    for (int dt = 0; dt < 2; ++dt)
#pragma unroll
      for (int i4 = 0; i4 < 4; ++i4) { u32x2 w; w.x = pk2(sc * O[dt][4 * i4], sc * O[dt][4 * i4 + 1]); w.y = pk2(sc * O[dt][4 * i4 + 2], sc * O[dt][4 * i4 + 3]); *(u32x2*)(op + dt * 32 + 8 * i4 + 4 * h) = w; }
  }
}
constexpr size_t HG_Q = WS_BIG, HG_K = WS_BIG + 64 * MiB, HG_V = WS_BIG + 128 * MiB, HG_G = WS_BIG + 192 * MiB, HG_LF = WS_BIG + 256 * MiB;
DI void hgrn_scan_phase(int wv, const P& p, LAS unsigned char* lds, float* sumsq) {
  const bf16_t* hq = (const bf16_t*)(p.ws + HG_Q); const bf16_t* hk = (const bf16_t*)(p.ws + HG_K); const bf16_t* hv = (const bf16_t*)(p.ws + HG_V);
  const _Float16* hlf = (const _Float16*)(p.ws + HG_LF);
  bf16_t* oraw = (bf16_t*)(p.ws + WS_TB);
  LAS bf16_t* Q = (LAS bf16_t*)lds; LAS bf16_t* Kr = (LAS bf16_t*)(lds + 17408); LAS float* BC = (LAS float*)(lds + 34816); LAS bf16_t* KDT = (LAS bf16_t*)(lds + 68608);
  LAS bf16_t* VT = (LAS bf16_t*)(lds + 87040); LAS bf16_t* ST = (LAS bf16_t*)(lds + 91648); LAS bf16_t* AB = (LAS bf16_t*)(lds + 100352);
  LAS float* SEG = (LAS float*)(lds + 109568); LAS float* DEC = (LAS float*)(lds + 111616); LAS _Float16* LF = (LAS _Float16*)(lds + 112128);
  int tid_ = wv * 64 + lane_id_(); asm volatile("" : "+v"(tid_)); const int tid = tid_, wid = tid >> 6, lane = tid & 63, fr = lane & 15, fq = lane >> 4;
  for (int it = blockIdx.x; it < 256; it += gridDim.x) {
    const int b = it >> 5, hh = (it >> 2) & 7, vq = it & 3;
    __syncthreads();
    for (int i = tid; i < 32 * 136 / 2; i += 512) ((LAS unsigned*)ST)[i] = 0u;
    f32x4 sreg[2]; sreg[0] = (f32x4){0.f, 0.f, 0.f, 0.f}; sreg[1] = sreg[0];
    u32x4 pq[2], pkk[2], plf[2], pv;
    const size_t gb = (size_t)(b * SEQ) * 1024 + hh * 128;
    auto prefetch = [&](int c) {
#pragma unroll
      for (int i = 0; i < 2; ++i) { const int idx = tid + 512 * i, row = idx >> 4, c8 = (idx & 15) * 8; const size_t off = gb + (size_t)(c * 64 + row) * 1024 + c8;
        pq[i] = *(const u32x4*)(hq + off); pkk[i] = *(const u32x4*)(hk + off); plf[i] = *(const u32x4*)(hlf + off); }
      if (tid < 256) { const int row = tid >> 2, c8 = (tid & 3) * 8; pv = *(const u32x4*)(hv + gb + (size_t)(c * 64 + row) * 1024 + vq * 32 + c8); }
    };
    prefetch(0);
    for (int c = 0; c < 64; ++c) {
      __syncthreads();
#pragma unroll
      for (int i = 0; i < 2; ++i) { const int idx = tid + 512 * i, row = idx >> 4, c8 = (idx & 15) * 8;
        *(LAS u32x4*)(Q + row * 136 + c8) = pq[i]; *(LAS u32x4*)(Kr + row * 136 + c8) = pkk[i]; *(LAS u32x4*)(LF + row * 128 + c8) = plf[i]; }
      if (tid < 256) { const int row = tid >> 2, c8 = (tid & 3) * 8; const bf16x8 vv = __builtin_bit_cast(bf16x8, pv);
#pragma unroll
        for (int i = 0; i < 8; ++i) VT[(c8 + i) * 72 + row] = (bf16_t)vv[i]; }
      if (c + 1 < 64) prefetch(c + 1);
      __syncthreads();
      const int kx = tid & 127, seg = tid >> 7;
      float bl[16];
      { float run = 0.f;
#pragma unroll
        for (int i = 0; i < 16; ++i) { run += (float)LF[(16 * seg + i) * 128 + kx]; bl[i] = run; }
        SEG[seg * 128 + kx] = run; }
      __syncthreads();
      { float pre = 0.f, blast = 0.f;
#pragma unroll
        for (int s2 = 0; s2 < 4; ++s2) { const float v = SEG[s2 * 128 + kx]; blast += v; if (s2 < seg) pre += v; }
        u32x4 w0, w1; float kd[16];
#pragma unroll
        for (int i = 0; i < 16; ++i) { const float bc = pre + bl[i]; BC[(16 * seg + i) * 132 + kx] = bc; kd[i] = bf2f(Kr[(16 * seg + i) * 136 + kx]) * __expf(blast - bc); }
#pragma unroll
        for (int j = 0; j < 4; ++j) { w0[j] = pk2(kd[2 * j], kd[2 * j + 1]); w1[j] = pk2(kd[8 + 2 * j], kd[8 + 2 * j + 1]); }
        *(LAS u32x4*)(KDT + kx * 72 + 16 * seg) = w0; *(LAS u32x4*)(KDT + kx * 72 + 16 * seg + 8) = w1;
        if (seg == 0) DEC[kx] = __expf(blast); }
      __syncthreads();
      const int mt = wid >> 1, vt = wid & 1;
      f32x4 oacc = (f32x4){0.f, 0.f, 0.f, 0.f}, a0 = oacc, a1 = oacc;
      const int J0 = 2 * vt;
#pragma unroll
      for (int ks = 0; ks < 4; ++ks) {
        const int kb = 32 * ks + 8 * fq, trow = 16 * mt + fr;
        const bf16x8 qv = *(const LAS bf16x8*)(Q + trow * 136 + kb);
        const f32x4 bc0 = *(const LAS f32x4*)(BC + trow * 132 + kb), bc1 = *(const LAS f32x4*)(BC + trow * 132 + kb + 4);
        const f32x4 r0 = *(const LAS f32x4*)(BC + (16 * mt) * 132 + kb), r1 = *(const LAS f32x4*)(BC + (16 * mt) * 132 + kb + 4);
        u32x4 ai, aq;
#pragma unroll
        for (int j = 0; j < 4; ++j) {
          const float q0 = bf2f((bf16_t)qv[2 * j]), q1 = bf2f((bf16_t)qv[2 * j + 1]);
          const float b0 = j < 2 ? bc0[2 * j] : bc1[2 * j - 4], b1 = j < 2 ? bc0[2 * j + 1] : bc1[2 * j - 3];
          const float rr0 = j < 2 ? r0[2 * j] : r1[2 * j - 4], rr1 = j < 2 ? r0[2 * j + 1] : r1[2 * j - 3];
          ai[j] = pk2(q0 * __expf(b0), q1 * __expf(b1)); aq[j] = pk2(q0 * __expf(b0 - rr0), q1 * __expf(b1 - rr1));
        }
        const bf16x8 sb = *(const LAS bf16x8*)(ST + (16 * vt + fr) * 136 + kb);
        oacc = MFMA16(__builtin_bit_cast(bf16x8, ai), sb, oacc);
#pragma unroll
        for (int jj = 0; jj < 2; ++jj) {
          const int J = J0 + jj; if (J > mt) continue;
          const int srow = 16 * J + fr;
          const bf16x8 kv = *(const LAS bf16x8*)(Kr + srow * 136 + kb);
          const f32x4 c0 = *(const LAS f32x4*)(BC + srow * 132 + kb), c1 = *(const LAS f32x4*)(BC + srow * 132 + kb + 4);
          u32x4 bk;
#pragma unroll
          for (int j = 0; j < 4; ++j) {
            const float k0 = bf2f((bf16_t)kv[2 * j]), k1 = bf2f((bf16_t)kv[2 * j + 1]);
            const float b0 = j < 2 ? c0[2 * j] : c1[2 * j - 4], b1 = j < 2 ? c0[2 * j + 1] : c1[2 * j - 3];
            const float rr0 = j < 2 ? r0[2 * j] : r1[2 * j - 4], rr1 = j < 2 ? r0[2 * j + 1] : r1[2 * j - 3];
            bk[j] = pk2(k0 * __expf(fminf(rr0 - b0, 80.f)), k1 * __expf(fminf(rr1 - b1, 80.f)));
          }
          if (jj == 0) a0 = MFMA16(__builtin_bit_cast(bf16x8, aq), __builtin_bit_cast(bf16x8, bk), a0);
          else a1 = MFMA16(__builtin_bit_cast(bf16x8, aq), __builtin_bit_cast(bf16x8, bk), a1);
        }
      }
#pragma unroll
      for (int jj = 0; jj < 2; ++jj) { const int J = J0 + jj;
#pragma unroll
        for (int reg = 0; reg < 4; ++reg) { const int tt = 16 * mt + 4 * fq + reg, ss = 16 * J + fr; const float v = jj == 0 ? a0[reg] : a1[reg];
          AB[tt * 72 + ss] = (J <= mt && ss <= tt) ? f2bf(v) : (bf16_t)0; } }
      __syncthreads();
#pragma unroll
      for (int k2 = 0; k2 < 2; ++k2) {
        const bf16x8 af = *(const LAS bf16x8*)(AB + (16 * mt + fr) * 72 + 32 * k2 + 8 * fq);
        const bf16x8 vb = *(const LAS bf16x8*)(VT + (16 * vt + fr) * 72 + 32 * k2 + 8 * fq);
        oacc = MFMA16(af, vb, oacc);
      }
#pragma unroll
      for (int reg = 0; reg < 4; ++reg) {
        const int tok = b * SEQ + c * 64 + 16 * mt + 4 * fq + reg; const float v = oacc[reg];
        oraw[(size_t)tok * 1024 + hh * 128 + vq * 32 + 16 * vt + fr] = f2bf(v);
        float sq = v * v; sq += __shfl_xor(sq, 1); sq += __shfl_xor(sq, 2); sq += __shfl_xor(sq, 4); sq += __shfl_xor(sq, 8);
        if (fr == 0) atomicAdd(sumsq + (size_t)tok * 8 + hh, sq);
      }
      { const f32x4 dc = *(const LAS f32x4*)(DEC + 16 * wid + 4 * fq);
        sreg[0] *= dc; sreg[1] *= dc;
#pragma unroll
        for (int k2 = 0; k2 < 2; ++k2) {
          const bf16x8 af = *(const LAS bf16x8*)(KDT + (16 * wid + fr) * 72 + 32 * k2 + 8 * fq);
#pragma unroll
          for (int v2 = 0; v2 < 2; ++v2) { const bf16x8 vb = *(const LAS bf16x8*)(VT + (16 * v2 + fr) * 72 + 32 * k2 + 8 * fq); sreg[v2] = MFMA16(af, vb, sreg[v2]); }
        }
#pragma unroll
        for (int v2 = 0; v2 < 2; ++v2) { u32x2 w; w.x = pk2(sreg[v2][0], sreg[v2][1]); w.y = pk2(sreg[v2][2], sreg[v2][3]); *(LAS u32x2*)(ST + (16 * v2 + fr) * 136 + 16 * wid + 4 * fq) = w; }
      }
    }
  }
}
DI void hgrn_norm_phase(int wv, const P& p, int slot) {
  const bf16_t* oraw = (const bf16_t*)(p.ws + WS_TB); const bf16_t* hg = (const bf16_t*)(p.ws + HG_G); const float* sumsq = (const float*)(p.ws + WS_SUMSQ);
  bf16_t* ob = (bf16_t*)(p.ws + WS_O); const float* gain = p.hg_gain + slot * 128;
  int tid_ = wv * 64 + lane_id_(); asm volatile("" : "+v"(tid_)); const size_t gtid = (size_t)blockIdx.x * 512 + tid_, gsz = (size_t)gridDim.x * 512;
  for (size_t i = gtid; i < (size_t)MTOK * 1024 / 8; i += gsz) {
    const size_t e = i * 8; const int row = (int)(e >> 10), col = (int)(e & 1023), hh = col >> 7, vv = col & 127;
    const float rs = rsqrtf(sumsq[(size_t)row * 8 + hh] * (1.0f / 128.0f) + 1e-6f);
    const bf16x8 o8 = *(const bf16x8*)(oraw + e), g8 = *(const bf16x8*)(hg + e);
    u32x4 w;
#pragma unroll
    for (int j = 0; j < 4; ++j) w[j] = pk2(bf2f((bf16_t)o8[2 * j]) * rs * gain[vv + 2 * j] * bf2f((bf16_t)g8[2 * j]), bf2f((bf16_t)o8[2 * j + 1]) * rs * gain[vv + 2 * j + 1] * bf2f((bf16_t)g8[2 * j + 1]));
    *(u32x4*)(ob + e) = w;
  }
}
#define REP_NSA 1
#define REP_CONV 1
#define REP_CMP 1
#define REP_MISC 1
#define REP_DOWN 1
#define REP_HG 1
#ifndef SKIP_MIXERS
#define SKIP_MIXERS 0
#endif
__global__ void __launch_bounds__(512, 2) mega_fwd(P p) {
  extern __shared__ __attribute__((aligned(16))) unsigned char lds_raw[];
  LAS unsigned char* lds = (LAS unsigned char*)lds_raw;
  cg::grid_group grid = cg::this_grid();
  const int wv = __builtin_amdgcn_readfirstlane((int)(threadIdx.x >> 6));
  volatile LAS unsigned* xst = (volatile LAS unsigned*)(lds + LDS_BYTES - 16);
  if (wv == 0 && lane_id_() < 4) xst[lane_id_()] = 0u;
  __syncthreads();
  const XcdBarrier xb = xcd_barrier_post(wv, (unsigned*)(p.ws + WS_BAR), xst);
#define GSYNC() xcd_barrier(wv, xb)
  unsigned char* ws = p.ws;
  float* stats = (float*)(ws + WS_STATS);
  bf16_t* tb = (bf16_t*)(ws + WS_TB); bf16_t* Hb = (bf16_t*)(ws + WS_BIG); bf16_t* ob = (bf16_t*)(ws + WS_O);
  init_phase(wv, p);
  for (int L = 0; L < 4; ++L) {
    for (int rep = 0; rep < p.rep_conv; ++rep) convert_phase(wv, p, L, lds);
    if (L == 0) grid.sync(); else GSYNC();
    const int kind = L % 3, slot = L / 3;
    for (int s = 0; s < 3; ++s) {
      const int lnp = L * 3 + s - 1;
      const float* stp = lnp >= 0 ? stats + (size_t)lnp * MTOK * 2 : nullptr;
      pg8::Gemm gr; float scale;
      if (s != 1) {
        pg8::Gemm g; g.A = tb; g.Bt = (const bf16_t*)(ws + (s == 0 ? W_GU1 : W_GU2)); g.M = MTOK; g.N = 5632; g.K = DM;
        pg8::StaticOrder S; S.init(g.M, g.N, gridDim.x, blockIdx.x);
        EpiUp E; E.H = Hb; E.stats = stp; E.c1 = (const float*)(ws + (s == 0 ? C_GU1 : C_GU2)); E.c2 = E.c1 + 5632;
        pg8::gemm_phase(wv, lds, g, S, E);
        GSYNC();
        gr.A = Hb; gr.Bt = (const bf16_t*)(ws + (s == 0 ? W_D1 : W_D2)); gr.M = MTOK; gr.N = DM; gr.K = DFF; scale = 0.5f;
      } else {
        pg8::Gemm g; g.A = tb; g.Bt = (const bf16_t*)(ws + W_IN); g.M = MTOK; g.N = kind == 0 ? 2816 : (kind == 1 ? 4096 : 1280); g.K = DM;
        pg8::StaticOrder S; S.init(g.M, g.N, gridDim.x, blockIdx.x);
        EpiIn E; E.mode = kind == 1 ? 1 : 0; E.h = Hb; E.ld = g.N; E.stats = stp; E.c1 = (const float*)(ws + C_IN); E.c2 = E.c1 + 4096; E.lbv = (const float*)(ws + C_LBV);
        E.hq = (bf16_t*)(ws + HG_Q); E.hk = (bf16_t*)(ws + HG_K); E.hv = (bf16_t*)(ws + HG_V); E.hg = (bf16_t*)(ws + HG_G); E.hlf = (_Float16*)(ws + HG_LF);
        pg8::gemm_phase(wv, lds, g, S, E);
        GSYNC();
#if !SKIP_MIXERS
        if (kind == 0) {
          for (int rep = 0; rep < p.rep_cmp; ++rep) nsa_compress_phase(wv, p, lds);
          GSYNC();
          for (int rep = 0; rep < p.rep_nsa; ++rep) { if (rep) GSYNC(); nsa_attn_phase(wv, p, lds); }
        }
        else if (kind == 1) {
          for (int rep = p.rep_hg - 1; rep >= 0; --rep) hgrn_scan_phase(wv, p, lds, (float*)(ws + (rep ? WS_KC : WS_SUMSQ)));
          GSYNC(); hgrn_norm_phase(wv, p, slot); }
        else {
          for (int rep = 0; rep < p.rep_misc; ++rep) swa_attn_phase(wv, p, slot, lds);
        }
#endif
        GSYNC();
        gr.A = ob; gr.Bt = (const bf16_t*)(ws + W_OUT); gr.M = MTOK; gr.N = DM; gr.K = DM; scale = 1.0f;
      }
      pg8::StaticOrder S2; S2.init(gr.M, gr.N, gridDim.x, blockIdx.x);
      EpiRes R; R.T = p.out; R.Tin = lnp >= 0 ? p.out : p.x; R.stats_prev = stp; R.g = p.ln_gain + (size_t)(lnp >= 0 ? lnp : 0) * DM; R.b = p.ln_bias + (size_t)(lnp >= 0 ? lnp : 0) * DM;
      R.stats_new = stats + (size_t)(lnp + 1) * MTOK * 2; R.tb = tb; R.scale = scale;
      for (int rep = (s != 1 ? p.rep_down : 1) - 1; rep >= 0; --rep) {
        if (rep) { R.T = (float*)(ws + WS_BIG + 192 * MiB); R.tb = (bf16_t*)(ws + WS_O); R.stats_new = (float*)(ws + WS_KC); }
        else { R.T = p.out; R.tb = tb; R.stats_new = stats + (size_t)(lnp + 1) * MTOK * 2; }
        pg8::gemm_phase(wv, lds, gr, S2, R);
        GSYNC();
      }
    }
  }
  final_ln(wv, p, stats + (size_t)11 * MTOK * 2, p.ln_gain + 11 * DM, p.ln_bias + 11 * DM);
}

extern "C" void kernel_launch(void* const* d_in, const int* in_sizes, int n_in, void* d_out, int out_size, void* d_ws, size_t ws_size, hipStream_t stream) {
  static int grid = 0;
  if (grid == 0) {
    if (n_in != 22 || ws_size < WS_END) { fprintf(stderr, "kernel_launch: unexpected n_in %d / ws_size %zu (need %zu)\n", n_in, ws_size, (size_t)WS_END); grid = -1; return; }
    int dev = 0, cus = 0, per_cu = 0;
    hipGetDevice(&dev); hipDeviceGetAttribute(&cus, hipDeviceAttributeMultiprocessorCount, dev);
    if (hipFuncSetAttribute((const void*)mega_fwd, hipFuncAttributeMaxDynamicSharedMemorySize, LDS_BYTES) != hipSuccess) { fprintf(stderr, "hipFuncSetAttribute failed\n"); grid = -1; return; }
    hipOccupancyMaxActiveBlocksPerMultiprocessor(&per_cu, (const void*)mega_fwd, 512, LDS_BYTES);
    if (per_cu < 1) { fprintf(stderr, "occupancy query says %d blocks/CU\n", per_cu); per_cu = 1; }
    (void)hipGetLastError();
    grid = cus * 1;
  }
  if (grid < 0) return;
  if (hipMemsetAsync((char*)d_ws + WS_BAR, 0, 16384, stream) != hipSuccess) { fprintf(stderr, "memset failed\n"); return; }
  P p{};
  const float** pp = (const float**)&p;
  for (int i = 0; i < 22; ++i) pp[i] = (const float*)d_in[i];
  p.out = (float*)d_out; p.ws = (unsigned char*)d_ws;
  p.rep_nsa = REP_NSA; p.rep_conv = REP_CONV; p.rep_cmp = REP_CMP; p.rep_misc = REP_MISC; p.rep_down = REP_DOWN; p.rep_hg = REP_HG;
  void* args[] = {&p};
  hipError_t e = hipLaunchCooperativeKernel((const void*)mega_fwd, dim3(grid), dim3(512), args, LDS_BYTES, stream);
  if (e != hipSuccess) fprintf(stderr, "cooperative launch failed: %s (grid %d)\n", hipGetErrorString(e), grid);
}
```

Before: 9.456 ms.

## Remove null-stats branches with dummy LN tables and batch epilogue row loads

Replaces the nullptr stats and gain/bias special cases with precomputed identity-LN tables (dummy stats giving mean 0 and rstd 1, plus gain and bias tables offset by one layer). This makes row_affine and the residual epilogue branch-free. The epilogues now precompute the per-row affine values up front and batch the residual Tin loads two rows at a time for more memory-level parallelism. Workspace pointers are laundered through asm to stop hoisting and lower register pressure, and the NSA bias path is split into a far and a near branch. Rep-count plumbing for an epilogue-repeat probe is also added; it is set to 1 by default.

```diff
diff --git a/kernel.hip b/kernel.hip
--- a/kernel.hip
+++ b/kernel.hip
@@ -21,7 +21,8 @@
 constexpr size_t C_GU1 = W_C, C_GU2 = C_GU1 + 2 * 5632 * 4, C_IN = C_GU2 + 2 * 5632 * 4, C_POSB = C_IN + 2 * 4096 * 4,
                  C_LBV = C_POSB + 2 * 256 * 4, C_BTAB = C_LBV + 1024 * 4, C_END = C_BTAB + 16 * 132 * 4;
 constexpr size_t WS_TB = 48 * MiB, WS_BIG = 112 * MiB, WS_O = 432 * MiB, WS_MISC = 496 * MiB;
-constexpr size_t WS_STATS = WS_MISC, WS_SUMSQ = WS_STATS + 3 * MiB, WS_KC = WS_SUMSQ + 1 * MiB, WS_VC = WS_KC + 1 * MiB, WS_BAR = WS_VC + 1 * MiB, WS_END = WS_BAR + 16384;
+constexpr size_t WS_DSTATS = WS_MISC, WS_STATS = WS_DSTATS + 262144, WS_SUMSQ = WS_STATS + 3 * MiB, WS_KC = WS_SUMSQ + 1 * MiB, WS_VC = WS_KC + 1 * MiB, WS_BAR = WS_VC + 1 * MiB,
+                 WS_G13 = WS_BAR + 16384, WS_B13 = WS_G13 + 13 * 4096, WS_END = WS_B13 + 13 * 4096;
 static_assert(C_END <= 48 * MiB, "weights region");
 constexpr int LDS_BYTES = 144 * 1024;
 
@@ -29,7 +30,7 @@
   const float *x, *rel_bias, *ln_gain, *ln_bias, *f1g, *f1u, *f1d, *f2g, *f2u, *f2d, *nsa_win, *nsa_wout, *nsa_pos, *nsa_w1, *nsa_w2,
       *hg_win, *hg_wout, *hg_gain, *hg_lb, *swa_win, *swa_wout, *swa_sinks;
   float* out; unsigned char* ws;
-  int rep_nsa, rep_conv, rep_cmp, rep_misc, rep_down, rep_hg;
+  int rep_nsa, rep_conv, rep_cmp, rep_misc, rep_down, rep_hg, rep_epi, rep_pad;
 };
 
 DI unsigned pk2(float a, float b) { typedef __bf16 bf2 __attribute__((ext_vector_type(2))); bf2 v; v[0] = (__bf16)a; v[1] = (__bf16)b; return __builtin_bit_cast(unsigned, v); }
@@ -181,7 +182,7 @@
       PG8_STAGE(PG8_SB(1, 1), b3 + hstep, voffA);
       PG8_WAIT_V(6); PG8_BAR; PG8_MMA(1, 1, At, B1); PG8_BAR;
     }
-    E(acc, cur, wr, wc, fr, fq);
+    for (int r_ = 0; r_ < E.reps; ++r_) E(acc, cur, wr, wc, fr, fq);
     if (!has_next) break;
 #pragma unroll
     for (int a = 0; a < 2; ++a)
@@ -199,21 +200,23 @@
 }
 }
 DI void row_affine(const float* stats, int row, float& a, float& bb, float& mu, float& rstd) {
-  if (stats) { const float s = stats[2 * row], ss = stats[2 * row + 1]; mu = s * (1.0f / 1024.0f); const float var = fmaxf(ss * (1.0f / 1024.0f) - mu * mu, 0.f); rstd = rsqrtf(var + 1e-5f); a = rstd; bb = -rstd * mu; }
-  else { a = 1.f; bb = 0.f; mu = 0.f; rstd = 1.f; }
+  const float s = stats[2 * row], ss = stats[2 * row + 1]; mu = s * (1.0f / 1024.0f); const float var = fmaxf(ss * (1.0f / 1024.0f) - mu * mu, 0.f); rstd = rsqrtf(var + 1e-5f); a = rstd; bb = -rstd * mu;
 }
 struct EpiUp {
-  bf16_t* H; const float* stats; const float* c1; const float* c2;
+  bf16_t* H; const float* stats; const float* c1; const float* c2; int reps;
   DI void operator()(const f32x4 (&acc)[2][2][4][2], const pg8::Unit& u, int wr, int wc, int fr, int fq) const {
     const int colg = u.pn * 256 + wc * 32 + 8 * fq, hcol = u.pn * 128 + wc * 32 + 8 * fq;
     f32x4 c1g[2], c2g[2], c1u[2], c2u[2];
 #pragma unroll
     for (int n = 0; n < 2; ++n) { c1g[n] = *(const f32x4*)(c1 + colg + 4 * n); c2g[n] = *(const f32x4*)(c2 + colg + 4 * n); c1u[n] = *(const f32x4*)(c1 + colg + 128 + 4 * n); c2u[n] = *(const f32x4*)(c2 + colg + 128 + 4 * n); }
+    float ra[8], rb[8];
+#pragma unroll
+    for (int i = 0; i < 8; ++i) { float mu, rstd; row_affine(stats, u.pm * 256 + (i >> 2) * 128 + wr * 64 + (i & 3) * 16 + fr, ra[i], rb[i], mu, rstd); }
 #pragma unroll
     for (int ai = 0; ai < 2; ++ai)
 #pragma unroll
       for (int m = 0; m < 4; ++m) {
-        const int row = u.pm * 256 + ai * 128 + wr * 64 + m * 16 + fr; float a, bb, mu, rstd; row_affine(stats, row, a, bb, mu, rstd);
+        const int row = u.pm * 256 + ai * 128 + wr * 64 + m * 16 + fr; const float a = ra[ai * 4 + m], bb = rb[ai * 4 + m];
         u32x4 w;
 #pragma unroll
         for (int n = 0; n < 2; ++n) {
@@ -229,44 +232,52 @@
   }
 };
 struct EpiRes {
-  float* T; const float* Tin; const float* stats_prev; const float* g; const float* b; float* stats_new; bf16_t* tb; float scale;
+  float* T; const float* Tin; const float* stats_prev; const float* g; const float* b; float* stats_new; bf16_t* tb; float scale; int reps;
   DI void operator()(const f32x4 (&acc)[2][2][4][2], const pg8::Unit& u, int wr, int wc, int fr, int fq) const {
     const int col0 = u.pn * 256 + wc * 32 + 8 * fq;
-    f32x4 gv[2][2], bv[2][2];
-#pragma unroll
-    for (int bj = 0; bj < 2; ++bj)
-#pragma unroll
-      for (int n = 0; n < 2; ++n) { gv[bj][n] = *(const f32x4*)(g + col0 + bj * 128 + 4 * n); bv[bj][n] = *(const f32x4*)(b + col0 + bj * 128 + 4 * n); }
+    float rmu[8], rrs[8];
+#pragma unroll
+    for (int i = 0; i < 8; ++i) { float a, bb; row_affine(stats_prev, u.pm * 256 + (i >> 2) * 128 + wr * 64 + (i & 3) * 16 + fr, a, bb, rmu[i], rrs[i]); }
 #pragma unroll
     for (int ai = 0; ai < 2; ++ai)
 #pragma unroll
-      for (int m = 0; m < 4; ++m) {
-        const int row = u.pm * 256 + ai * 128 + wr * 64 + m * 16 + fr; float a, bb, mu, rstd; row_affine(stats_prev, row, a, bb, mu, rstd);
-        float rs = 0.f, rq = 0.f;
-#pragma unroll
-        for (int bj = 0; bj < 2; ++bj) {
-          u32x4 w;
-#pragma unroll
-          for (int n = 0; n < 2; ++n) {
-            const size_t off = (size_t)row * DM + col0 + bj * 128 + 4 * n;
-            f32x4 tp = *(const f32x4*)(Tin + off);
-            if (stats_prev) tp = (tp - mu) * rstd * gv[bj][n] + bv[bj][n];
-            const f32x4 tn = tp * ALPHA + acc[ai][bj][m][n] * scale;
-            *(f32x4*)(T + off) = tn;
-            w[2 * n] = pk2(tn[0], tn[1]); w[2 * n + 1] = pk2(tn[2], tn[3]);
-            rs += tn[0] + tn[1] + tn[2] + tn[3]; rq += tn[0] * tn[0] + tn[1] * tn[1] + tn[2] * tn[2] + tn[3] * tn[3];
+      for (int mp = 0; mp < 2; ++mp) {
+        f32x4 tpv[2][2][2];
+#pragma unroll
+        for (int mm = 0; mm < 2; ++mm)
+#pragma unroll
+          for (int bj = 0; bj < 2; ++bj)
+#pragma unroll
+            for (int n = 0; n < 2; ++n) tpv[mm][bj][n] = *(const f32x4*)(Tin + (size_t)(u.pm * 256 + ai * 128 + wr * 64 + (2 * mp + mm) * 16 + fr) * DM + col0 + bj * 128 + 4 * n);
+#pragma unroll
+        for (int mm = 0; mm < 2; ++mm) {
+          const int m = 2 * mp + mm, row = u.pm * 256 + ai * 128 + wr * 64 + m * 16 + fr; const float mu = rmu[ai * 4 + m], rstd = rrs[ai * 4 + m];
+          float rs = 0.f, rq = 0.f;
+#pragma unroll
+          for (int bj = 0; bj < 2; ++bj) {
+            u32x4 w;
+#pragma unroll
+            for (int n = 0; n < 2; ++n) {
+              const size_t off = (size_t)row * DM + col0 + bj * 128 + 4 * n;
+              f32x4 tp = tpv[mm][bj][n];
+              tp = (tp - mu) * rstd * (*(const f32x4*)(g + col0 + bj * 128 + 4 * n)) + *(const f32x4*)(b + col0 + bj * 128 + 4 * n);
+              const f32x4 tn = tp * ALPHA + acc[ai][bj][m][n] * scale;
+              *(f32x4*)(T + off) = tn;
+              w[2 * n] = pk2(tn[0], tn[1]); w[2 * n + 1] = pk2(tn[2], tn[3]);
+              rs += tn[0] + tn[1] + tn[2] + tn[3]; rq += tn[0] * tn[0] + tn[1] * tn[1] + tn[2] * tn[2] + tn[3] * tn[3];
+            }
+            *(u32x4*)(tb + (size_t)row * DM + col0 + bj * 128) = w;
           }
-          *(u32x4*)(tb + (size_t)row * DM + col0 + bj * 128) = w;
+          rs += __shfl_xor(rs, 16); rs += __shfl_xor(rs, 32); rq += __shfl_xor(rq, 16); rq += __shfl_xor(rq, 32);
+          if (fq == 0) { atomicAdd(stats_new + 2 * row, rs); atomicAdd(stats_new + 2 * row + 1, rq); }
         }
-        rs += __shfl_xor(rs, 16); rs += __shfl_xor(rs, 32); rq += __shfl_xor(rq, 16); rq += __shfl_xor(rq, 32);
-        if (fq == 0) { atomicAdd(stats_new + 2 * row, rs); atomicAdd(stats_new + 2 * row + 1, rq); }
         asm volatile("" ::: "memory");
       }
   }
 };
 struct EpiIn {
   int mode; bf16_t* h; int ld; const float* stats; const float* c1; const float* c2; const float* lbv;
-  bf16_t *hq, *hk, *hv, *hg; _Float16* hlf;
+  bf16_t *hq, *hk, *hv, *hg; _Float16* hlf; int reps;
   template <int SECT>
   DI void body(const f32x4 (&acc)[2][2][4][2], const pg8::Unit& u, int wr, int wc, int fr, int fq) const {
     const int col0 = u.pn * 256 + wc * 32 + 8 * fq;
@@ -339,7 +350,8 @@
   __syncthreads();
 }
 
-DI void convert_phase(int wv, const P& p, int L, LAS unsigned char* lds) {
+DI void convert_phase(int wv, const P& p_, int L, LAS unsigned char* lds) {
+  P p = p_; { size_t z_ = 0; asm volatile("" : "+s"(z_)); p.ws = p_.ws + z_; }
   const int kind = L % 3, slot = L / 3;
   const int nin = kind == 0 ? 44 : (kind == 1 ? 64 : 20);
   const int njobs = 208 + nin + 16 + (kind == 0 ? 6 : 0);
@@ -378,9 +390,12 @@
   }
 }
 
-DI void init_phase(int wv, const P& p) {
+DI void init_phase(int wv, const P& p_) {
+  P p = p_; { size_t z_ = 0; asm volatile("" : "+s"(z_)); p.ws = p_.ws + z_; }
   int tid_ = wv * 64 + lane_id_(); asm volatile("" : "+v"(tid_)); const size_t gtid = (size_t)blockIdx.x * 512 + tid_, gsz = (size_t)gridDim.x * 512;
   for (size_t i = gtid; i < (4 * MiB) / 16; i += gsz) ((f32x4*)(p.ws + WS_STATS))[i] = (f32x4){0.f, 0.f, 0.f, 0.f};
+  for (size_t i = gtid; i < (size_t)MTOK; i += gsz) { ((float*)(p.ws + WS_DSTATS))[2 * i] = 0.f; ((float*)(p.ws + WS_DSTATS))[2 * i + 1] = 1024.0f * (1.0f - 1e-5f); }
+  if (gtid < 13 * 1024) { ((float*)(p.ws + WS_G13))[gtid] = gtid < 1024 ? 1.0f : p.ln_gain[gtid - 1024]; ((float*)(p.ws + WS_B13))[gtid] = gtid < 1024 ? 0.0f : p.ln_bias[gtid - 1024]; }
   for (size_t i = gtid; i < (size_t)MTOK * DM / 4; i += gsz) { const f32x4 v = ((const f32x4*)p.x)[i]; u32x2 w; w.x = pk2(v[0], v[1]); w.y = pk2(v[2], v[3]); ((u32x2*)(p.ws + WS_TB))[i] = w; }
   if (gtid < 16 * 132) { const int hd = (int)gtid / 132, d = (int)gtid % 132; int bk;
     if (d < 16) bk = d; else { const float v = logf((float)d / 16.0f) / 2.0794415416798357f * 16.0f; bk = 16 + (int)v; if (bk > 31 || d >= 128) bk = 31; }
@@ -390,7 +405,8 @@
     ((float*)(p.ws + C_LBV))[gtid] = e1 / (e0 + e1 + e2 + e3); }
 }
 
-DI void final_ln(int wv, const P& p, const float* stats, const float* g, const float* b) {
+DI void final_ln(int wv, const P& p_, const float* stats, const float* g, const float* b) {
+  P p = p_; { size_t z_ = 0; asm volatile("" : "+s"(z_)); p.ws = p_.ws + z_; }
   int tid_ = wv * 64 + lane_id_(); asm volatile("" : "+v"(tid_)); const size_t gtid = (size_t)blockIdx.x * 512 + tid_, gsz = (size_t)gridDim.x * 512;
   for (size_t i = gtid; i < (size_t)MTOK * DM / 4; i += gsz) {
     const int row = (int)(i >> 8), c = (int)(i & 255) * 4; float a, bb, mu, rstd; row_affine(stats, row, a, bb, mu, rstd);
@@ -436,15 +452,26 @@
     for (int sub = 0; sub < 2; ++sub)
 #pragma unroll
       for (int reg = 0; reg < 16; ++reg) s[sub][reg] = ok ? s[sub][reg] * QK_SCALE2 + bfar : -1e30f;
-  } else {
+  } else if (far) {
 #pragma unroll
     for (int sub = 0; sub < 2; ++sub)
 #pragma unroll
       for (int reg = 0; reg < 16; ++reg) {
         const int kk = sub * 32 + crow(reg, h); const int d = t - (base + kk * stride);
         const bool valid = (d >= 0) && (d < dmax) && ok;
-        float bias; if (far) bias = bfar; else { const int di = d < 0 ? 0 : (d > 128 ? 128 : d); bias = btl[di]; }
-        s[sub][reg] = valid ? s[sub][reg] * QK_SCALE2 + bias : -1e30f;
+        s[sub][reg] = valid ? s[sub][reg] * QK_SCALE2 + bfar : -1e30f;
+      }
+  } else {
+#pragma unroll
+    for (int sub = 0; sub < 2; ++sub)
+#pragma unroll
+      for (int reg = 0; reg < 16; ++reg) {
+        const int kk = sub * 32 + crow(reg, h); const int d = t - (base + kk * stride);
+        const bool valid = (d >= 0) && (d < dmax) && ok;
+        const int di = d < 0 ? 0 : (d > 128 ? 128 : d);
+        const float bsv = btl[di];
+        const float x = s[sub][reg] * QK_SCALE2 + bsv;
+        s[sub][reg] = valid ? x : -1e30f;
       }
   }
 }
@@ -507,7 +534,8 @@
     for (int reg = 0; reg < 16; ++reg) O[dt][reg] = 0.f;
 }
 
-DI void nsa_compress_phase(int wv, const P& p, LAS unsigned char* lds) {
+DI void nsa_compress_phase(int wv, const P& p_, LAS unsigned char* lds) {
+  P p = p_; { size_t z_ = 0; asm volatile("" : "+s"(z_)); p.ws = p_.ws + z_; }
   const bf16_t* hb = (const bf16_t*)(p.ws + WS_BIG); const int ld = 2816;
   int tid_ = wv * 64 + lane_id_(); asm volatile("" : "+v"(tid_)); const int tid = tid_, wid = wv, lane = tid & 63, fr = lane & 15, fq = lane >> 4;
   const int pw = wid & 3, half = wid >> 2;
@@ -563,7 +591,8 @@
   }
 }
 
-DI void nsa_attn_phase(int wv, const P& p, LAS unsigned char* lds) {
+DI void nsa_attn_phase(int wv, const P& p_, LAS unsigned char* lds) {
+  P p = p_; { size_t z_ = 0; asm volatile("" : "+s"(z_)); p.ws = p_.ws + z_; }
   const bf16_t* hb = (const bf16_t*)(p.ws + WS_BIG); const int ld = 2816;
   bf16_t* ob = (bf16_t*)(p.ws + WS_O);
   LAS bf16_t* KsB[2] = {(LAS bf16_t*)lds, (LAS bf16_t*)(lds + 17920)}; LAS bf16_t* VtB[2] = {(LAS bf16_t*)(lds + 9216), (LAS bf16_t*)(lds + 17920 + 9216)};
@@ -688,7 +717,8 @@
   }
 }
 
-DI void swa_attn_phase(int wv, const P& p, int slot, LAS unsigned char* lds) {
+DI void swa_attn_phase(int wv, const P& p_, int slot, LAS unsigned char* lds) {
+  P p = p_; { size_t z_ = 0; asm volatile("" : "+s"(z_)); p.ws = p_.ws + z_; }
   const bf16_t* hb = (const bf16_t*)(p.ws + WS_BIG); const int ld = 1280;
   bf16_t* ob = (bf16_t*)(p.ws + WS_O);
   LAS bf16_t* KsB[2] = {(LAS bf16_t*)lds, (LAS bf16_t*)(lds + 17920)}; LAS bf16_t* VtB[2] = {(LAS bf16_t*)(lds + 9216), (LAS bf16_t*)(lds + 17920 + 9216)};
@@ -726,7 +756,8 @@
   }
 }
 constexpr size_t HG_Q = WS_BIG, HG_K = WS_BIG + 64 * MiB, HG_V = WS_BIG + 128 * MiB, HG_G = WS_BIG + 192 * MiB, HG_LF = WS_BIG + 256 * MiB;
-DI void hgrn_scan_phase(int wv, const P& p, LAS unsigned char* lds, float* sumsq) {
+DI void hgrn_scan_phase(int wv, const P& p_, LAS unsigned char* lds, float* sumsq) {
+  P p = p_; { size_t z_ = 0; asm volatile("" : "+s"(z_)); p.ws = p_.ws + z_; }
   const bf16_t* hq = (const bf16_t*)(p.ws + HG_Q); const bf16_t* hk = (const bf16_t*)(p.ws + HG_K); const bf16_t* hv = (const bf16_t*)(p.ws + HG_V);
   const _Float16* hlf = (const _Float16*)(p.ws + HG_LF);
   bf16_t* oraw = (bf16_t*)(p.ws + WS_TB);
@@ -846,7 +877,8 @@
     }
   }
 }
-DI void hgrn_norm_phase(int wv, const P& p, int slot) {
+DI void hgrn_norm_phase(int wv, const P& p_, int slot) {
+  P p = p_; { size_t z_ = 0; asm volatile("" : "+s"(z_)); p.ws = p_.ws + z_; }
   const bf16_t* oraw = (const bf16_t*)(p.ws + WS_TB); const bf16_t* hg = (const bf16_t*)(p.ws + HG_G); const float* sumsq = (const float*)(p.ws + WS_SUMSQ);
   bf16_t* ob = (bf16_t*)(p.ws + WS_O); const float* gain = p.hg_gain + slot * 128;
   int tid_ = wv * 64 + lane_id_(); asm volatile("" : "+v"(tid_)); const size_t gtid = (size_t)blockIdx.x * 512 + tid_, gsz = (size_t)gridDim.x * 512;
@@ -866,6 +898,7 @@
 #define REP_MISC 1
 #define REP_DOWN 1
 #define REP_HG 1
+#define REP_EPI 1
 #ifndef SKIP_MIXERS
 #define SKIP_MIXERS 0
 #endif
@@ -880,28 +913,29 @@
   const XcdBarrier xb = xcd_barrier_post(wv, (unsigned*)(p.ws + WS_BAR), xst);
 #define GSYNC() xcd_barrier(wv, xb)
   unsigned char* ws = p.ws;
-  float* stats = (float*)(ws + WS_STATS);
-  bf16_t* tb = (bf16_t*)(ws + WS_TB); bf16_t* Hb = (bf16_t*)(ws + WS_BIG); bf16_t* ob = (bf16_t*)(ws + WS_O);
   init_phase(wv, p);
   for (int L = 0; L < 4; ++L) {
+    { size_t z_ = 0; asm volatile("" : "+s"(z_)); ws = p.ws + z_; }
     for (int rep = 0; rep < p.rep_conv; ++rep) convert_phase(wv, p, L, lds);
     if (L == 0) grid.sync(); else GSYNC();
     const int kind = L % 3, slot = L / 3;
     for (int s = 0; s < 3; ++s) {
+      { size_t z_ = 0; asm volatile("" : "+s"(z_)); ws = p.ws + z_; }
+      float* stats = (float*)(ws + WS_STATS); bf16_t* tb = (bf16_t*)(ws + WS_TB); bf16_t* Hb = (bf16_t*)(ws + WS_BIG); bf16_t* ob = (bf16_t*)(ws + WS_O);
       const int lnp = L * 3 + s - 1;
-      const float* stp = lnp >= 0 ? stats + (size_t)lnp * MTOK * 2 : nullptr;
+      const float* stp = (const float*)(ws + WS_DSTATS) + (size_t)(lnp + 1) * MTOK * 2;
       pg8::Gemm gr; float scale;
       if (s != 1) {
         pg8::Gemm g; g.A = tb; g.Bt = (const bf16_t*)(ws + (s == 0 ? W_GU1 : W_GU2)); g.M = MTOK; g.N = 5632; g.K = DM;
         pg8::StaticOrder S; S.init(g.M, g.N, gridDim.x, blockIdx.x);
-        EpiUp E; E.H = Hb; E.stats = stp; E.c1 = (const float*)(ws + (s == 0 ? C_GU1 : C_GU2)); E.c2 = E.c1 + 5632;
+        EpiUp E; E.reps = p.rep_epi; E.H = Hb; E.stats = stp; E.c1 = (const float*)(ws + (s == 0 ? C_GU1 : C_GU2)); E.c2 = E.c1 + 5632;
         pg8::gemm_phase(wv, lds, g, S, E);
         GSYNC();
         gr.A = Hb; gr.Bt = (const bf16_t*)(ws + (s == 0 ? W_D1 : W_D2)); gr.M = MTOK; gr.N = DM; gr.K = DFF; scale = 0.5f;
       } else {
         pg8::Gemm g; g.A = tb; g.Bt = (const bf16_t*)(ws + W_IN); g.M = MTOK; g.N = kind == 0 ? 2816 : (kind == 1 ? 4096 : 1280); g.K = DM;
         pg8::StaticOrder S; S.init(g.M, g.N, gridDim.x, blockIdx.x);
-        EpiIn E; E.mode = kind == 1 ? 1 : 0; E.h = Hb; E.ld = g.N; E.stats = stp; E.c1 = (const float*)(ws + C_IN); E.c2 = E.c1 + 4096; E.lbv = (const float*)(ws + C_LBV);
+        EpiIn E; E.reps = 1; E.mode = kind == 1 ? 1 : 0; E.h = Hb; E.ld = g.N; E.stats = stp; E.c1 = (const float*)(ws + C_IN); E.c2 = E.c1 + 4096; E.lbv = (const float*)(ws + C_LBV);
         E.hq = (bf16_t*)(ws + HG_Q); E.hk = (bf16_t*)(ws + HG_K); E.hv = (bf16_t*)(ws + HG_V); E.hg = (bf16_t*)(ws + HG_G); E.hlf = (_Float16*)(ws + HG_LF);
         pg8::gemm_phase(wv, lds, g, S, E);
         GSYNC();
@@ -922,7 +956,7 @@
         gr.A = ob; gr.Bt = (const bf16_t*)(ws + W_OUT); gr.M = MTOK; gr.N = DM; gr.K = DM; scale = 1.0f;
       }
       pg8::StaticOrder S2; S2.init(gr.M, gr.N, gridDim.x, blockIdx.x);
-      EpiRes R; R.T = p.out; R.Tin = lnp >= 0 ? p.out : p.x; R.stats_prev = stp; R.g = p.ln_gain + (size_t)(lnp >= 0 ? lnp : 0) * DM; R.b = p.ln_bias + (size_t)(lnp >= 0 ? lnp : 0) * DM;
+      EpiRes R; R.reps = 1; R.T = p.out; R.Tin = lnp >= 0 ? p.out : p.x; R.stats_prev = stp; R.g = (const float*)(ws + WS_G13) + (size_t)(lnp + 1) * DM; R.b = (const float*)(ws + WS_B13) + (size_t)(lnp + 1) * DM;
       R.stats_new = stats + (size_t)(lnp + 1) * MTOK * 2; R.tb = tb; R.scale = scale;
       for (int rep = (s != 1 ? p.rep_down : 1) - 1; rep >= 0; --rep) {
         if (rep) { R.T = (float*)(ws + WS_BIG + 192 * MiB); R.tb = (bf16_t*)(ws + WS_O); R.stats_new = (float*)(ws + WS_KC); }
@@ -932,7 +966,7 @@
       }
     }
   }
-  final_ln(wv, p, stats + (size_t)11 * MTOK * 2, p.ln_gain + 11 * DM, p.ln_bias + 11 * DM);
+  final_ln(wv, p, (float*)(ws + WS_STATS) + (size_t)11 * MTOK * 2, p.ln_gain + 11 * DM, p.ln_bias + 11 * DM);
 }
 
 extern "C" void kernel_launch(void* const* d_in, const int* in_sizes, int n_in, void* d_out, int out_size, void* d_ws, size_t ws_size, hipStream_t stream) {
@@ -953,7 +987,7 @@
   const float** pp = (const float**)&p;
   for (int i = 0; i < 22; ++i) pp[i] = (const float*)d_in[i];
   p.out = (float*)d_out; p.ws = (unsigned char*)d_ws;
-  p.rep_nsa = REP_NSA; p.rep_conv = REP_CONV; p.rep_cmp = REP_CMP; p.rep_misc = REP_MISC; p.rep_down = REP_DOWN; p.rep_hg = REP_HG;
+  p.rep_nsa = REP_NSA; p.rep_conv = REP_CONV; p.rep_cmp = REP_CMP; p.rep_misc = REP_MISC; p.rep_down = REP_DOWN; p.rep_hg = REP_HG; p.rep_epi = REP_EPI; p.rep_pad = 0;
   void* args[] = {&p};
   hipError_t e = hipLaunchCooperativeKernel((const void*)mega_fwd, dim3(grid), dim3(512), args, LDS_BYTES, stream);
   if (e != hipSuccess) fprintf(stderr, "cooperative launch failed: %s (grid %d)\n", hipGetErrorString(e), grid);
```

After: 9.277 ms. No clear change (-1.9%).
